# Optimization experiments

Measured on AMD Instinct MI355X. Metric: run time of the kernel, lower is better.

Reference implementation:

```python
"""One inference step (1 trunk layer) of a hybrid decoder: Griffin-style parallel
mLSTM (xLSTM matrix memory) + Mamba-2 SSD branches with learned per-channel sigmoid
merge gates, wrapped by a macaron pair of half-step SwiGLU FFNs, RMSNorm pre-norm,
adaLN shift/scale/gate conditioning from a per-sequence vector c, final RMSNorm.

Inputs:
  x_prompt (BATCH, SEQ, D_MODEL), x_sample (DEC_BATCH, DEC_SEQ, D_MODEL)
  c_prompt (BATCH, D_MODEL), c_sample (DEC_BATCH, D_MODEL)
  state_mlstm_C    (DEPTH, DEC_BATCH, M_HEADS, M_QK, M_V)   stabilised matrix memory
  state_mlstm_n    (DEPTH, DEC_BATCH, M_HEADS, M_QK)         stabilised normaliser
  state_mlstm_m    (DEPTH, DEC_BATCH, M_HEADS)               running-max stabiliser
  state_mlstm_conv (DEPTH, DEC_BATCH, CONV_W-1, 2*M_QK_W)    last q/k pre-conv rows
  state_ssm        (DEPTH, DEC_BATCH, S_HEADS, S_HEADDIM, S_STATE)
  state_ssm_conv   (DEPTH, DEC_BATCH, CONV_W-1, S_CONV_CH)   last x/B/C pre-conv rows
  followed by the per-layer weights (leading DEPTH axis) and final_norm (D_MODEL,).
Returns the tuple
  (y_prompt (BATCH,SEQ,D), y_sample (DEC_BATCH,DEC_SEQ,D),
   prompt states: C, n, m, mlstm_conv, ssm, ssm_conv  (leading DEPTH, BATCH),
   sample states: C, n, m, mlstm_conv, ssm, ssm_conv  (leading DEPTH, DEC_BATCH))
in the layouts of the state inputs above.
"""
import math
import jax, jax.numpy as jnp
from jax import lax
import numpy as np

D_MODEL = 1024
BATCH = 8
SEQ = 2048
DEPTH = 1
DEC_BATCH = 128
DEC_SEQ = 8

M_HEADS = 4
M_V = (2 * D_MODEL) // M_HEADS
M_QK = M_V // 2
M_QK_W = M_HEADS * M_QK
M_V_W = M_HEADS * M_V
S_INNER = 2 * D_MODEL
S_HEADDIM = 64
S_HEADS = S_INNER // S_HEADDIM
S_GROUPS = 4
S_HPG = S_HEADS // S_GROUPS
S_STATE = 128
S_CONV_CH = S_INNER + 2 * S_GROUPS * S_STATE
CONV_W = 4
D_FF = 2816
CHUNK = 128
EPS = 1e-6
N_MOD = 9
SPLITS = (M_QK_W, M_QK_W, M_V_W, M_V_W, M_HEADS, M_HEADS, S_INNER, S_CONV_CH, S_HEADS, D_MODEL, D_MODEL)
IN_W = 2 * M_QK_W + 2 * M_V_W + 2 * M_HEADS + S_INNER + S_CONV_CH + S_HEADS + 2 * D_MODEL


def _rmsnorm(x, g):
    x32 = x.astype(jnp.float32)
    y = x32 * lax.rsqrt(jnp.mean(x32 * x32, axis=-1, keepdims=True) + EPS)
    return (y * g.astype(jnp.float32)).astype(x.dtype)


def _modulate(xn, shift, scale):
    return xn * (1.0 + scale[:, None, :]) + shift[:, None, :]


def _swiglu(u, w1, w3, w2):
    return (jax.nn.silu(u @ w1) * (u @ w3)) @ w2


def _split_cols(a):
    idx = np.cumsum(np.array(SPLITS))[:-1].tolist()
    return jnp.split(a, idx, axis=-1)


def _causal_conv(x, buf, w, b):
    T = x.shape[1]
    xp = jnp.concatenate([buf, x], axis=1)
    out = xp[:, 0:T] * w[0]
    for j in range(1, CONV_W):
        out = out + xp[:, j:j + T] * w[j]
    return out + b, xp[:, -(CONV_W - 1):]


def _to_chunks(a, L):
    B, T = a.shape[0], a.shape[1]
    return jnp.moveaxis(a.reshape((B, T // L, L) + a.shape[2:]), 1, 0)


def _from_chunks(a):
    a = jnp.moveaxis(a, 0, 1)
    return a.reshape((a.shape[0], a.shape[1] * a.shape[2]) + a.shape[3:])


def _mlstm(q, k, v, i_pre, f_pre, C0, n0, m0):
    '''Stabilised mLSTM, chunkwise form identical to the per-token recurrence.
    q,k (B,T,H,DK), v (B,T,H,DV), gates (B,T,H); state C (B,H,DK,DV), n (B,H,DK), m (B,H).'''
    T = q.shape[1]
    L = math.gcd(T, CHUNK)
    f32 = jnp.float32
    q = q.astype(f32)
    k = k.astype(f32) * (M_QK ** -0.5)
    v = v.astype(f32)
    ig = i_pre.astype(f32)
    lf = jax.nn.log_sigmoid(f_pre.astype(f32))
    mask = jnp.tril(jnp.ones((L, L), dtype=bool))[None, :, :, None]

    def step(carry, inp):
        C, n, m = carry
        qc, kc, vc, ic, lfc = inp
        b = jnp.cumsum(lfc, axis=1)
        dmat = jnp.where(mask, b[:, :, None, :] - b[:, None, :, :] + ic[:, None, :, :], -jnp.inf)
        inter = b + m[:, None, :]
        mt = jnp.maximum(inter, jnp.max(dmat, axis=2))
        w_tok = jnp.exp(dmat - mt[:, :, None, :])
        w_st = jnp.exp(inter - mt)
        s = jnp.einsum('bthd,bshd->btsh', qc, kc) * w_tok
        num = jnp.einsum('btsh,bshv->bthv', s, vc) + w_st[..., None] * jnp.einsum('bthd,bhdv->bthv', qc, C)
        den = jnp.sum(s, axis=2) + w_st * jnp.einsum('bthd,bhd->bth', qc, n)
        h = num / jnp.maximum(jnp.abs(den), jnp.exp(-mt))[..., None]
        m_new = mt[:, -1]
        b_last = b[:, -1]
        ws = jnp.exp(b_last[:, None, :] - b + ic - m_new[:, None, :])
        decay = jnp.exp(b_last + m - m_new)
        C_new = decay[..., None, None] * C + jnp.einsum('bsh,bshd,bshv->bhdv', ws, kc, vc)
        n_new = decay[..., None] * n + jnp.einsum('bsh,bshd->bhd', ws, kc)
        return (C_new, n_new, m_new), h

    xs = (_to_chunks(q, L), _to_chunks(k, L), _to_chunks(v, L), _to_chunks(ig, L), _to_chunks(lf, L))
    (C1, n1, m1), h = lax.scan(step, (C0.astype(f32), n0.astype(f32), m0.astype(f32)), xs)
    return _from_chunks(h), C1, n1, m1


def _ssd(x, dt, A, Bm, Cm, h0):
    '''Mamba-2 SSD, chunked scan identical to h_t = exp(dt A) h_{t-1} + dt B_t x_t, y_t = C_t h_t.
    x (B,T,G,E,P), dt (B,T,G,E), A (G,E), Bm/Cm (B,T,G,N), h0 (B,G,E,P,N).'''
    T = x.shape[1]
    L = math.gcd(T, CHUNK)
    mask = jnp.tril(jnp.ones((L, L), dtype=bool))[None, :, :, None, None]

    def step(h, inp):
        xc, dtc, bc, cc = inp
        cum = jnp.cumsum(dtc * A, axis=1)
        lmat = jnp.exp(jnp.where(mask, cum[:, :, None] - cum[:, None, :], -jnp.inf))
        xdt = xc * dtc[..., None]
        cb = jnp.einsum('btgn,bsgn->btsg', cc, bc)
        y = (jnp.einsum('btsg,btsge,bsgep->btgep', cb, lmat, xdt)
             + jnp.exp(cum)[..., None] * jnp.einsum('btgn,bgepn->btgep', cc, h))
        decay = jnp.exp(cum[:, -1:] - cum)
        h_new = (jnp.exp(cum[:, -1])[..., None, None] * h
                 + jnp.einsum('bsgn,bsge,bsgep->bgepn', bc, decay, xdt))
        return h_new, y

    xs = (_to_chunks(x, L), _to_chunks(dt, L), _to_chunks(Bm, L), _to_chunks(Cm, L))
    h1, y = lax.scan(step, h0, xs)
    return _from_chunks(y), h1


def _layer(x, c, st, p):
    C0, n0, m0, mconv0, ssm0, sconv0 = st
    Bsz, T, _ = x.shape
    f32 = jnp.float32
    mod = jax.nn.silu(c) @ p['ada_w'] + p['ada_b']
    sh1, sc1, g1, sh2, sc2, g2, sh3, sc3, g3 = jnp.split(mod, N_MOD, axis=-1)
    u = _modulate(_rmsnorm(x, p['norm_ff1']), sh1, sc1)
    x = x + 0.5 * g1[:, None, :] * _swiglu(u, p['ff1_w1'], p['ff1_w3'], p['ff1_w2'])
    u = _modulate(_rmsnorm(x, p['norm_mix']), sh2, sc2)
    mq, mk, mv, mo, mi, mf, z, xbc, dtp, ga, gb = _split_cols(u @ p['w_in'])
    qk, mconv1 = _causal_conv(jnp.concatenate([mq, mk], axis=-1), mconv0, p['m_conv_w'], p['m_conv_b'])
    qk = jax.nn.silu(qk)
    q = qk[..., :M_QK_W].reshape(Bsz, T, M_HEADS, M_QK)
    k = qk[..., M_QK_W:].reshape(Bsz, T, M_HEADS, M_QK)
    v = mv.reshape(Bsz, T, M_HEADS, M_V)
    i_pre = mi + p['m_if_b'][:M_HEADS]
    f_pre = mf + p['m_if_b'][M_HEADS:]
    hm, C1, n1, m1 = _mlstm(q, k, v, i_pre, f_pre, C0, n0, m0)
    mu = jnp.mean(hm, axis=-1, keepdims=True)
    var = jnp.mean(jnp.square(hm - mu), axis=-1, keepdims=True)
    hm = (hm - mu) * lax.rsqrt(var + EPS) * p['m_head_g'].astype(f32).reshape(M_HEADS, M_V)
    hm = hm * jax.nn.sigmoid(mo.astype(f32)).reshape(Bsz, T, M_HEADS, M_V)
    ya = hm.reshape(Bsz, T, M_V_W).astype(x.dtype) @ p['w_pa']
    xbc, sconv1 = _causal_conv(xbc, sconv0, p['s_conv_w'], p['s_conv_b'])
    xbc = jax.nn.silu(xbc).astype(f32)
    xs = xbc[..., :S_INNER].reshape(Bsz, T, S_GROUPS, S_HPG, S_HEADDIM)
    Bm = xbc[..., S_INNER:S_INNER + S_GROUPS * S_STATE].reshape(Bsz, T, S_GROUPS, S_STATE)
    Cm = xbc[..., S_INNER + S_GROUPS * S_STATE:].reshape(Bsz, T, S_GROUPS, S_STATE)
    dt = jax.nn.softplus((dtp + p['s_dt_bias']).astype(f32)).reshape(Bsz, T, S_GROUPS, S_HPG)
    A = -jnp.exp(p['s_A_log'].astype(f32)).reshape(S_GROUPS, S_HPG)
    h0 = ssm0.astype(f32).reshape(Bsz, S_GROUPS, S_HPG, S_HEADDIM, S_STATE)
    ys, h1 = _ssd(xs, dt, A, Bm, Cm, h0)
    ys = ys + p['s_D'].astype(f32).reshape(S_GROUPS, S_HPG)[..., None] * xs
    gated = ys.reshape(Bsz, T, S_INNER) * jax.nn.silu(z.astype(f32))
    gg = gated.reshape(Bsz, T, S_GROUPS, S_INNER // S_GROUPS)
    gg = gg * lax.rsqrt(jnp.mean(gg * gg, axis=-1, keepdims=True) + EPS)
    gated = gg.reshape(Bsz, T, S_INNER) * p['s_norm_g'].astype(f32)
    yb = gated.astype(x.dtype) @ p['w_pb']
    ssm1 = h1.reshape(Bsz, S_HEADS, S_HEADDIM, S_STATE)
    merged = jax.nn.sigmoid(ga) * ya + jax.nn.sigmoid(gb) * yb
    x = x + g2[:, None, :] * (merged @ p['w_out'])
    u = _modulate(_rmsnorm(x, p['norm_ff2']), sh3, sc3)
    x = x + 0.5 * g3[:, None, :] * _swiglu(u, p['ff2_w1'], p['ff2_w3'], p['ff2_w2'])
    return x, (C1, n1, m1, mconv1, ssm1, sconv1)


def setup_inputs(seed: int = 0) -> dict:
    key = jax.random.key(seed)
    ks = iter(jax.random.split(key, 48))
    f32 = jnp.float32

    def nrm(shape, scale):
        return jax.random.normal(next(ks), shape, f32) * scale

    def gain(shape):
        return 1.0 + nrm(shape, 0.05)

    D = D_MODEL
    dt0 = jnp.exp(jax.random.uniform(next(ks), (DEPTH, S_HEADS), f32, math.log(1e-3), math.log(1e-1)))
    f_bias = jnp.linspace(3.0, 6.0, M_HEADS, dtype=f32)[None, :] + nrm((DEPTH, M_HEADS), 0.1)
    return {
        'x_prompt': nrm((BATCH, SEQ, D), 1.0),
        'x_sample': nrm((DEC_BATCH, DEC_SEQ, D), 1.0),
        'c_prompt': nrm((BATCH, D), 1.0),
        'c_sample': nrm((DEC_BATCH, D), 1.0),
        'state_mlstm_C': nrm((DEPTH, DEC_BATCH, M_HEADS, M_QK, M_V), M_QK ** -0.5),
        'state_mlstm_n': nrm((DEPTH, DEC_BATCH, M_HEADS, M_QK), M_QK ** -0.5),
        'state_mlstm_m': nrm((DEPTH, DEC_BATCH, M_HEADS), 0.5),
        'state_mlstm_conv': nrm((DEPTH, DEC_BATCH, CONV_W - 1, 2 * M_QK_W), 1.0),
        'state_ssm': nrm((DEPTH, DEC_BATCH, S_HEADS, S_HEADDIM, S_STATE), 0.1),
        'state_ssm_conv': nrm((DEPTH, DEC_BATCH, CONV_W - 1, S_CONV_CH), 1.0),
        'ada_w': nrm((DEPTH, D, N_MOD * D), 0.5 * D ** -0.5),
        'ada_b': nrm((DEPTH, N_MOD * D), 0.02),
        'norm_ff1': gain((DEPTH, D)),
        'ff1_w1': nrm((DEPTH, D, D_FF), D ** -0.5),
        'ff1_w3': nrm((DEPTH, D, D_FF), D ** -0.5),
        'ff1_w2': nrm((DEPTH, D_FF, D), D_FF ** -0.5),
        'norm_mix': gain((DEPTH, D)),
        'w_in': nrm((DEPTH, D, IN_W), D ** -0.5),
        'm_conv_w': nrm((DEPTH, CONV_W, 2 * M_QK_W), CONV_W ** -0.5),
        'm_conv_b': nrm((DEPTH, 2 * M_QK_W), 0.02),
        'm_if_b': jnp.concatenate([nrm((DEPTH, M_HEADS), 0.1), f_bias], axis=-1),
        'm_head_g': gain((DEPTH, M_V_W)),
        'w_pa': nrm((DEPTH, M_V_W, D), M_V_W ** -0.5),
        's_conv_w': nrm((DEPTH, CONV_W, S_CONV_CH), CONV_W ** -0.5),
        's_conv_b': nrm((DEPTH, S_CONV_CH), 0.02),
        's_dt_bias': dt0 + jnp.log(-jnp.expm1(-dt0)),
        's_A_log': jnp.log(jax.random.uniform(next(ks), (DEPTH, S_HEADS), f32, 1.0, 16.0)),
        's_D': 1.0 + nrm((DEPTH, S_HEADS), 0.1),
        's_norm_g': gain((DEPTH, S_INNER)),
        'w_pb': nrm((DEPTH, S_INNER, D), S_INNER ** -0.5),
        'w_out': nrm((DEPTH, D, D), D ** -0.5),
        'norm_ff2': gain((DEPTH, D)),
        'ff2_w1': nrm((DEPTH, D, D_FF), D ** -0.5),
        'ff2_w3': nrm((DEPTH, D, D_FF), D ** -0.5),
        'ff2_w2': nrm((DEPTH, D_FF, D), D_FF ** -0.5),
        'final_norm': gain((D,)),
    }


def reference(x_prompt, x_sample, c_prompt, c_sample, state_mlstm_C, state_mlstm_n, state_mlstm_m,
              state_mlstm_conv, state_ssm, state_ssm_conv, ada_w, ada_b, norm_ff1, ff1_w1, ff1_w3,
              ff1_w2, norm_mix, w_in, m_conv_w, m_conv_b, m_if_b, m_head_g, w_pa, s_conv_w, s_conv_b,
              s_dt_bias, s_A_log, s_D, s_norm_g, w_pb, w_out, norm_ff2, ff2_w1, ff2_w3, ff2_w2,
              final_norm):
    f32 = jnp.float32
    Bp = x_prompt.shape[0]
    hp, hs = x_prompt, x_sample
    new_p, new_s = [], []
    for l in range(DEPTH):
        p = {'ada_w': ada_w[l], 'ada_b': ada_b[l], 'norm_ff1': norm_ff1[l], 'ff1_w1': ff1_w1[l],
             'ff1_w3': ff1_w3[l], 'ff1_w2': ff1_w2[l], 'norm_mix': norm_mix[l], 'w_in': w_in[l],
             'm_conv_w': m_conv_w[l], 'm_conv_b': m_conv_b[l], 'm_if_b': m_if_b[l],
             'm_head_g': m_head_g[l], 'w_pa': w_pa[l], 's_conv_w': s_conv_w[l],
             's_conv_b': s_conv_b[l], 's_dt_bias': s_dt_bias[l], 's_A_log': s_A_log[l],
             's_D': s_D[l], 's_norm_g': s_norm_g[l], 'w_pb': w_pb[l], 'w_out': w_out[l],
             'norm_ff2': norm_ff2[l], 'ff2_w1': ff2_w1[l], 'ff2_w3': ff2_w3[l], 'ff2_w2': ff2_w2[l]}
        st_p = (jnp.zeros((Bp, M_HEADS, M_QK, M_V), f32),
                jnp.zeros((Bp, M_HEADS, M_QK), f32),
                jnp.zeros((Bp, M_HEADS), f32),
                jnp.zeros((Bp, CONV_W - 1, 2 * M_QK_W), x_prompt.dtype),
                jnp.zeros((Bp, S_HEADS, S_HEADDIM, S_STATE), f32),
                jnp.zeros((Bp, CONV_W - 1, S_CONV_CH), x_prompt.dtype))
        st_s = (state_mlstm_C[l], state_mlstm_n[l], state_mlstm_m[l], state_mlstm_conv[l],
                state_ssm[l], state_ssm_conv[l])
        hp, sp = _layer(hp, c_prompt, st_p, p)
        hs, ss = _layer(hs, c_sample, st_s, p)
        new_p.append(sp)
        new_s.append(ss)
    y_prompt = _rmsnorm(hp, final_norm)
    y_sample = _rmsnorm(hs, final_norm)
    pC, pn, pm, pmc, pssm, psc = [jnp.stack([s[i] for s in new_p]) for i in range(6)]
    sC, sn, sm, smc, sssm, ssc = [jnp.stack([s[i] for s in new_s]) for i in range(6)]
    return (y_prompt, y_sample, pC, pn, pm, pmc, pssm, psc, sC, sn, sm, smc, sssm, ssc)
```

## Files before the change

### kernel.hip

```cpp
#include <hip/hip_runtime.h>
#include <hip/hip_cooperative_groups.h>
#include <cstdio>
#include <cstdint>
namespace cg = cooperative_groups;

#ifndef MK_LAUNCH_PER_PHASE
#define MK_LAUNCH_PER_PHASE 0
#endif

constexpr int DM = 1024, SEQ = 2048, NBP = 8, NBS = 128, TS = 8;
constexpr int MP = NBP * SEQ, MS = NBS * TS, MT = MP + MS, NBID = NBP + NBS;
constexpr int DFF = 2816, NMOD = 9 * DM;
constexpr int ZP = 13568;
constexpr int ZQ = 0, ZK = 1024, ZV = 2048, ZO = 4096, ZZ = 6144, ZX = 8192, ZGA = 11264, ZGB = 12288, ZG = 13312;
constexpr float EPS = 1e-6f;
constexpr int NTHREADS = 512;

constexpr size_t MiB = 1u << 20;
constexpr size_t WS_CTL = 0;
constexpr size_t WS_WUP1 = 1 * MiB;
constexpr size_t WS_WDN1 = WS_WUP1 + 11 * MiB;
constexpr size_t WS_WUP2 = WS_WDN1 + 6 * MiB;
constexpr size_t WS_WDN2 = WS_WUP2 + 11 * MiB;
constexpr size_t WS_WIN = WS_WDN2 + 6 * MiB;
constexpr size_t WS_WPA = WS_WIN + 27 * MiB;
constexpr size_t WS_WPB = WS_WPA + 4 * MiB;
constexpr size_t WS_WOUT = WS_WPB + 4 * MiB;
constexpr size_t WS_MOD = WS_WOUT + 2 * MiB;
constexpr size_t WS_U = WS_MOD + 5 * MiB;
constexpr size_t WS_H = WS_U + 34 * MiB;
constexpr size_t WS_X1 = WS_H + 94 * MiB;
constexpr size_t WS_ZIN = WS_X1 + 68 * MiB;
constexpr size_t WS_GATES = WS_ZIN + 451 * MiB;
constexpr size_t WS_YS = WS_GATES + 5 * MiB;
constexpr size_t WS_DEN = WS_YS + 68 * MiB;
constexpr size_t WS_HA = WS_DEN + 1 * MiB;
constexpr size_t WS_HB = WS_HA + 68 * MiB;
constexpr size_t WS_CV = WS_HA;
constexpr size_t WS_XS = WS_CV + 170 * MiB;
constexpr size_t WS_U2 = WS_ZIN;
constexpr size_t WS_FDN1 = WS_XS + 4 * MiB;
constexpr size_t WS_FDN2 = WS_FDN1 + 6 * MiB;
constexpr size_t WS_FPA = WS_FDN2 + 6 * MiB;
constexpr size_t WS_FPB = WS_FPA + 4 * MiB;
constexpr size_t WS_FOUT = WS_FPB + 4 * MiB;
constexpr size_t WS_FG = WS_FOUT + 2 * MiB;
constexpr size_t WS_SC = WS_FG + 1 * MiB;
constexpr size_t WS_END = WS_SC + 1 * MiB;
constexpr int CW_CNT = 4096, CNT_STRIDE = 5120;
constexpr size_t WS_NUM = WS_H;
constexpr size_t WS_TMP = WS_YS;
static_assert(WS_END <= 1024 * MiB, "workspace map");

#define LAS __attribute__((address_space(3)))
typedef unsigned short bf16_t;
typedef short bf16x8 __attribute__((ext_vector_type(8)));
typedef short s16x4 __attribute__((ext_vector_type(4)));
typedef float f32x4 __attribute__((ext_vector_type(4)));
typedef float f32x2 __attribute__((ext_vector_type(2)));
typedef unsigned u32x4 __attribute__((ext_vector_type(4)));
typedef int v8i_t __attribute__((ext_vector_type(8)));
typedef unsigned u32x2 __attribute__((ext_vector_type(2)));

typedef __bf16 bf16x2_t __attribute__((ext_vector_type(2)));
__device__ __forceinline__ unsigned cvt_pk_bf16(float lo, float hi) { const bf16x2_t v = {(__bf16)lo, (__bf16)hi}; return __builtin_bit_cast(unsigned, v); }
__device__ __forceinline__ float bf2f(unsigned short b) { return __uint_as_float(((unsigned)b) << 16); }
__device__ __forceinline__ float bflo(unsigned w) { return __uint_as_float(w << 16); }
__device__ __forceinline__ float bfhi(unsigned w) { return __uint_as_float(w & 0xffff0000u); }
constexpr float F8_SA = 8.0f, F8_SW = 1024.0f, F8_INV = 1.0f / (8.0f * 1024.0f);
__device__ __forceinline__ float f8c(float x) { return fminf(fmaxf(x, -448.0f), 448.0f); }
__device__ __forceinline__ unsigned pack4_fp8(float a, float b, float c, float d, float s) {
    int w = 0; w = __builtin_amdgcn_cvt_pk_fp8_f32(f8c(a * s), f8c(b * s), w, false); w = __builtin_amdgcn_cvt_pk_fp8_f32(f8c(c * s), f8c(d * s), w, true); return (unsigned)w; }
__device__ __forceinline__ float fast_exp(float x) { return __builtin_amdgcn_exp2f(x * 1.4426950408889634f); }
__device__ __forceinline__ float sigmoidf_(float x) { return __builtin_amdgcn_rcpf(1.0f + fast_exp(-x)); }
__device__ __forceinline__ float siluf_(float x) { return x * sigmoidf_(x); }
__device__ __forceinline__ u32x4 pack8(const float (&v)[8], float s) {
    u32x4 w; w.x = cvt_pk_bf16(v[0] * s, v[1] * s); w.y = cvt_pk_bf16(v[2] * s, v[3] * s); w.z = cvt_pk_bf16(v[4] * s, v[5] * s); w.w = cvt_pk_bf16(v[6] * s, v[7] * s); return w;
}
__device__ __forceinline__ u32x2 pack4(const f32x4 v) { u32x2 w; w.x = cvt_pk_bf16(v[0], v[1]); w.y = cvt_pk_bf16(v[2], v[3]); return w; }
__device__ __forceinline__ void unpack8(const u32x4 v, float (&x)[8]) { x[0] = bflo(v.x); x[1] = bfhi(v.x); x[2] = bflo(v.y); x[3] = bfhi(v.y); x[4] = bflo(v.z); x[5] = bfhi(v.z); x[6] = bflo(v.w); x[7] = bfhi(v.w); }
__device__ __forceinline__ size_t fo_index(int r, int k, int K) { return ((size_t)((r >> 4) * (K >> 5) + (k >> 5))) * 512 + (size_t)((((r & 15) + 16 * ((k >> 3) & 3)) << 3) + (k & 7)); }
__device__ __forceinline__ float wave_scan_add(float v) {
    v += __builtin_bit_cast(float, __builtin_amdgcn_update_dpp(0, __builtin_bit_cast(int, v), 0x111, 0xf, 0xf, true));
    v += __builtin_bit_cast(float, __builtin_amdgcn_update_dpp(0, __builtin_bit_cast(int, v), 0x112, 0xf, 0xf, true));
    v += __builtin_bit_cast(float, __builtin_amdgcn_update_dpp(0, __builtin_bit_cast(int, v), 0x114, 0xf, 0xf, true));
    v += __builtin_bit_cast(float, __builtin_amdgcn_update_dpp(0, __builtin_bit_cast(int, v), 0x118, 0xf, 0xf, true));
    v += __builtin_bit_cast(float, __builtin_amdgcn_update_dpp(0, __builtin_bit_cast(int, v), 0x142, 0xa, 0xf, true));
    v += __builtin_bit_cast(float, __builtin_amdgcn_update_dpp(0, __builtin_bit_cast(int, v), 0x143, 0xc, 0xf, true));
    return v;
}
__device__ __forceinline__ float wave_scan_max(float v) {
    const int ninf = (int)0xff800000u;
    v = fmaxf(v, __builtin_bit_cast(float, __builtin_amdgcn_update_dpp(ninf, __builtin_bit_cast(int, v), 0x111, 0xf, 0xf, false)));
    v = fmaxf(v, __builtin_bit_cast(float, __builtin_amdgcn_update_dpp(ninf, __builtin_bit_cast(int, v), 0x112, 0xf, 0xf, false)));
    v = fmaxf(v, __builtin_bit_cast(float, __builtin_amdgcn_update_dpp(ninf, __builtin_bit_cast(int, v), 0x114, 0xf, 0xf, false)));
    v = fmaxf(v, __builtin_bit_cast(float, __builtin_amdgcn_update_dpp(ninf, __builtin_bit_cast(int, v), 0x118, 0xf, 0xf, false)));
    v = fmaxf(v, __builtin_bit_cast(float, __builtin_amdgcn_update_dpp(ninf, __builtin_bit_cast(int, v), 0x142, 0xa, 0xf, false)));
    v = fmaxf(v, __builtin_bit_cast(float, __builtin_amdgcn_update_dpp(ninf, __builtin_bit_cast(int, v), 0x143, 0xc, 0xf, false)));
    return v;
}
__device__ __forceinline__ float wave_sum(float v) { return __builtin_bit_cast(float, __builtin_amdgcn_readlane(__builtin_bit_cast(int, wave_scan_add(v)), 63)); }

struct Params {
    const float* in[36];
    float* out;
    unsigned char* ws;
    int ph_lo, ph_hi, itm, pad;
};

namespace pg8 {
constexpr int BM = 256, BK = 64, HALF = 128, HTB = HALF * BK * 2, STAGE_BYTES = 8 * HTB, NXCD = 8, WGM = 8;
__host__ __device__ __forceinline__ int lds_byte(int r, int c) { const int st = (r >> 4) * 2 + (c >> 5), rr = r & 15, cc = c & 31, ob = rr * 64 + cc * 2; return st * 1024 + (ob ^ (((ob >> 9) & 1) << 5)); }
__host__ __device__ __forceinline__ void stage_rc(int b, int& R, int& C) { const int st = b / 1024, sb = b % 1024, swz = sb ^ (((sb >> 9) & 1) << 5); R = (st >> 1) * 16 + swz / 64; C = (st & 1) * 32 + (swz % 64) / 2; }
__host__ __device__ __forceinline__ int perm32(int rho) { const int n = rho >> 4, i = rho & 15; return 8 * (i >> 2) + 4 * n + (i & 3); }

struct Unit { int pm, pn, w; };
struct Gemm { const bf16_t* A0; const bf16_t* A1; const bf16_t* B0; const bf16_t* B1; int K; };
typedef unsigned u32x8_t __attribute__((ext_vector_type(8)));
__device__ __forceinline__ v8i_t cat8(const bf16x8 x0, const bf16x8 x1) { const u32x4 l = __builtin_bit_cast(u32x4, x0), h = __builtin_bit_cast(u32x4, x1); const u32x8_t c = __builtin_shufflevector(l, h, 0, 1, 2, 3, 4, 5, 6, 7); return __builtin_bit_cast(v8i_t, c); }

struct OrderSample { int c;
    __device__ bool next(int i, Unit& u) const { if (i > 0 || c >= 208) return false; const int x = c & 7, j = c >> 3; u.pm = 64 + (x >> 1); u.pn = (x & 1) * 26 + j; u.w = 0; return true; } };
struct OrderPrompt { int c;
    __device__ bool next(int i, Unit& u) const { const int x = c & 7, j = c >> 3; int q; if (j < 24) { if (i >= 17) return false; q = i * 24 + j; } else { if (i >= 1) return false; q = 408 + (j - 24); }
        u.pm = 8 * x + (q & 7); u.pn = q >> 3; u.w = 0; return true; } };
struct Order {
    int nM, nN, nwg, G, c, dual;
    __device__ void init(int M, int N, int G_, int c_, int dual_) { nM = M / BM; nN = N / BM; nwg = nM * nN; G = G_; c = c_; dual = dual_; }
    __device__ void init_from(int M, int N, int G_, int c_, int first, int lim) { nM = M / BM; nN = N / BM; nwg = lim; G = G_; c = first + c_; dual = 0; }
    __device__ bool next(int i, Unit& u) const {
        const int ti = dual ? (i >> 1) : i;
        const long L = (long)ti * G + c; if (L >= nwg) return false;
        int wgid = (int)L; { const int tot = nM * nN, q = tot / NXCD, r = tot % NXCD, xcd = wgid % NXCD, off = wgid / NXCD; wgid = (xcd < r ? xcd * (q + 1) : r * (q + 1) + (xcd - r) * q) + off; }
        const int nig = WGM * nN, gid = wgid / nig, fm = gid * WGM, gsz = (nM - fm) < WGM ? (nM - fm) : WGM;
        u.pm = fm + ((wgid % nig) % gsz); u.pn = (wgid % nig) / gsz; u.w = dual ? (i & 1) : 0; return true;
    }
};

template <class Epi, bool ALIGN_EPI = true, class Ord = Order, bool FP8 = false>
__device__ __forceinline__ void gemm_phase(LAS unsigned char* lds, const Gemm g, const Ord& S, const Epi E) {
    const int tid = threadIdx.x, wid = __builtin_amdgcn_readfirstlane(tid >> 6), lane = tid & 63, wr = wid >> 2, wc = wid & 3, fr = lane & 15, fq = lane >> 4;
    const int K = g.K, nt = K / BK;
    unsigned voffA[2], voffB[2];
#pragma unroll
    for (int i = 0; i < 2; ++i) { int R, C; stage_rc(tid * 16 + i * 8192, R, C); const int Rb = Epi::PERM ? ((R & ~31) + perm32(R & 31)) : R;
        voffA[i] = (unsigned)(R * K + C) * 2u; voffB[i] = (unsigned)(Rb * K + C) * 2u; }
    const size_t kstep = (size_t)(BK * 2);
    const size_t hstep = (size_t)HALF * K * 2;
    const size_t tstep = 2 * hstep;
    const unsigned ldsw = (unsigned)wid * 1024u;
    const int aoff = lds_byte(wr * 64 + fr, fq * 8), boff = lds_byte(wc * 32 + fr, fq * 8);
#define PG8_SA(b, h) (((b) * 2 + (h)) * HTB)
#define PG8_SB(b, h) ((4 + (b) * 2 + (h)) * HTB)
#define PG8_STAGE(bufoff, gbase, voff) do { _Pragma("unroll") for (int _i = 0; _i < 2; ++_i) \
        __builtin_amdgcn_global_load_lds((const unsigned*)((const char*)(gbase) + (voff)[_i]), (LAS unsigned*)(lds + (bufoff) + ldsw + _i * 8192), 16, 0, 0); } while (0)
#define PG8_LDA(dst, b, h) do { _Pragma("unroll") for (int m = 0; m < 4; ++m) _Pragma("unroll") for (int k = 0; k < 2; ++k) dst[m][k] = *(const LAS bf16x8*)(lds + PG8_SA(b, h) + aoff + m * 2048 + k * 1024); } while (0)
#define PG8_LDB(dst, b, h) do { _Pragma("unroll") for (int n = 0; n < 2; ++n) _Pragma("unroll") for (int k = 0; k < 2; ++k) dst[n][k] = *(const LAS bf16x8*)(lds + PG8_SB(b, h) + boff + n * 2048 + k * 1024); } while (0)
#define PG8_CAT8(x0, x1) cat8((x0), (x1))
#define PG8_MMA(ai, bj, At, Bt) do { __builtin_amdgcn_s_setprio(1); _Pragma("unroll") for (int m = 0; m < 4; ++m) _Pragma("unroll") for (int n = 0; n < 2; ++n) { \
        if constexpr (FP8) { const v8i_t b8_ = PG8_CAT8(Bt[n][0], Bt[n][1]), a8_ = PG8_CAT8(At[m][0], At[m][1]); \
            asm volatile("v_mfma_scale_f32_16x16x128_f8f6f4 %0, %1, %2, %0, %3, %3 op_sel_hi:[0,0,0]" : "+v"(acc[ai][bj][m][n]) : "v"(b8_), "v"(a8_), "v"(f8one)); } \
        else { _Pragma("unroll") for (int k = 0; k < 2; ++k) acc[ai][bj][m][n] = __builtin_amdgcn_mfma_f32_16x16x32_bf16(Bt[n][k], At[m][k], acc[ai][bj][m][n], 0, 0, 0); } } __builtin_amdgcn_s_setprio(0); } while (0)
#define PG8_WAIT_V(n) asm volatile("s_waitcnt vmcnt(" #n ")" ::: "memory")
#define PG8_WAIT_L(n) asm volatile("s_waitcnt lgkmcnt(" #n ")" ::: "memory")
#define PG8_BAR __builtin_amdgcn_s_barrier()
#define PG8_SCHED __builtin_amdgcn_sched_barrier(0)
    Unit cur, nxt; int ui = 0;
    if (!S.next(0, cur)) return;
    const int f8one = 0x7F7F7F7F;
    f32x4 acc[2][2][4][2];
#pragma unroll
    for (int a = 0; a < 2; ++a)
#pragma unroll
        for (int b = 0; b < 2; ++b)
#pragma unroll
            for (int m = 0; m < 4; ++m)
#pragma unroll
                for (int n = 0; n < 2; ++n) acc[a][b][m][n] = (f32x4){0.f, 0.f, 0.f, 0.f};
    bf16x8 At[4][2], B0[2][2], B1[2][2];
    const char* cA = (const char*)(cur.w ? g.A1 : g.A0) + (size_t)cur.pm * tstep; const char* cB = (const char*)(cur.w ? g.B1 : g.B0) + (size_t)cur.pn * tstep;
    PG8_STAGE(PG8_SB(0, 0), cB, voffB); PG8_STAGE(PG8_SB(0, 1), cB + hstep, voffB); PG8_STAGE(PG8_SA(0, 0), cA, voffA); PG8_STAGE(PG8_SA(0, 1), cA + hstep, voffA);
    if (wr == 1) PG8_BAR;
    PG8_WAIT_V(2); PG8_BAR;
    PG8_STAGE(PG8_SB(1, 0), cB + kstep, voffB); PG8_STAGE(PG8_SA(1, 0), cA + kstep, voffA); PG8_STAGE(PG8_SB(1, 1), cB + hstep + kstep, voffB);
    PG8_WAIT_V(6); PG8_BAR;
    for (;;) {
        const bool has_next = S.next(ui + 1, nxt);
        const char* nA = has_next ? (const char*)(nxt.w ? g.A1 : g.A0) + (size_t)nxt.pm * tstep : cA; const char* nB = has_next ? (const char*)(nxt.w ? g.B1 : g.B0) + (size_t)nxt.pn * tstep : cB;
        for (int t = 0; t < nt; t += 2) {
            const bool last = (t == nt - 2);
            const char* a1 = cA + (size_t)(t + 1) * kstep;
            const char* a2 = last ? nA : cA + (size_t)(t + 2) * kstep; const char* b2 = last ? nB : cB + (size_t)(t + 2) * kstep;
            const char* a3 = a2 + kstep; const char* b3 = b2 + kstep;
            PG8_LDB(B0, 0, 0); PG8_LDB(B1, 0, 1); PG8_SCHED; PG8_LDA(At, 0, 0); PG8_STAGE(PG8_SA(1, 1), a1 + hstep, voffA);
            PG8_WAIT_V(8); PG8_WAIT_L(0); PG8_BAR; PG8_MMA(0, 0, At, B0); PG8_MMA(0, 1, At, B1); PG8_BAR; PG8_SCHED;
            PG8_LDA(At, 0, 1); PG8_STAGE(PG8_SB(0, 0), b2, voffB); PG8_STAGE(PG8_SB(0, 1), b2 + hstep, voffB); PG8_STAGE(PG8_SA(0, 0), a2, voffA);
            PG8_WAIT_V(8); PG8_WAIT_L(0); PG8_BAR; PG8_MMA(1, 0, At, B0); PG8_MMA(1, 1, At, B1); PG8_BAR; PG8_SCHED;
            PG8_LDB(B0, 1, 0); PG8_LDB(B1, 1, 1); PG8_SCHED; PG8_LDA(At, 1, 0); PG8_STAGE(PG8_SA(0, 1), a2 + hstep, voffA);
            PG8_WAIT_V(8); PG8_WAIT_L(0); PG8_BAR; PG8_MMA(0, 0, At, B0); PG8_MMA(0, 1, At, B1); PG8_BAR; PG8_SCHED;
            PG8_LDA(At, 1, 1); PG8_STAGE(PG8_SB(1, 0), b3, voffB); PG8_STAGE(PG8_SB(1, 1), b3 + hstep, voffB); PG8_STAGE(PG8_SA(1, 0), a3, voffA);
            PG8_WAIT_V(8); PG8_WAIT_L(0); PG8_BAR; PG8_MMA(1, 0, At, B0); PG8_MMA(1, 1, At, B1); PG8_BAR; PG8_SCHED;
        }
        if constexpr (ALIGN_EPI) { if (wr == 0) PG8_BAR; }
        if constexpr (FP8) asm volatile("s_nop 15\n\ts_nop 15" ::: "memory");
        if constexpr (!Epi::AFTER_DRAIN) E(acc, cur, wr, wc, fr, fq);
        if (!has_next) break;
#pragma unroll
        for (int a = 0; a < 2; ++a)
#pragma unroll
            for (int b = 0; b < 2; ++b)
#pragma unroll
                for (int m = 0; m < 4; ++m)
#pragma unroll
                    for (int n = 0; n < 2; ++n) acc[a][b][m][n] = (f32x4){0.f, 0.f, 0.f, 0.f};
        cur = nxt; cA = nA; cB = nB; ++ui;
        if constexpr (ALIGN_EPI) { if (wr == 1) PG8_BAR; }
    }
    PG8_WAIT_V(0);
    if constexpr (!ALIGN_EPI) { if (wr == 0) PG8_BAR; }
    PG8_BAR;
    if constexpr (Epi::AFTER_DRAIN) E.fused(acc, cur, wr, wc, fr, fq, lds, wid, lane);
#undef PG8_SA
#undef PG8_SB
#undef PG8_STAGE
#undef PG8_LDA
#undef PG8_LDB
#undef PG8_MMA
#undef PG8_WAIT_V
#undef PG8_WAIT_L
#undef PG8_BAR
#undef PG8_SCHED
}

__device__ __forceinline__ int bid_of_row(int row) { return row < MP ? (row >> 11) : (NBP + ((row - MP) >> 3)); }

struct EpiSwiGLU {
    static constexpr bool PERM = true, AFTER_DRAIN = false;
    bf16_t* H; float inv;
    __device__ __forceinline__ void operator()(const f32x4 (&acc)[2][2][4][2], const Unit& u, int wr, int wc, int fr, int fq) const {
        const int row0 = u.pm * BM + wr * 64 + fr, hc0 = u.pn * 128 + wc * 32 + 8 * fq; const float inv_ = inv;
#pragma unroll
        for (int ai = 0; ai < 2; ++ai)
#pragma unroll
            for (int m = 0; m < 4; ++m) { const f32x4 a0 = acc[ai][0][m][0] * inv_, a1 = acc[ai][0][m][1] * inv_, b0 = acc[ai][1][m][0] * inv_, b1 = acc[ai][1][m][1] * inv_;
                u32x4 w; w.x = cvt_pk_bf16(siluf_(a0[0]) * b0[0], siluf_(a0[1]) * b0[1]); w.y = cvt_pk_bf16(siluf_(a0[2]) * b0[2], siluf_(a0[3]) * b0[3]);
                w.z = cvt_pk_bf16(siluf_(a1[0]) * b1[0], siluf_(a1[1]) * b1[1]); w.w = cvt_pk_bf16(siluf_(a1[2]) * b1[2], siluf_(a1[3]) * b1[3]);
                const int row = row0 + ai * HALF + m * 16;
                if (u.pm < MP / BM) *(u32x2*)((unsigned char*)H + (size_t)row * DFF + hc0) = (u32x2){pack4_fp8(siluf_(a0[0]) * b0[0], siluf_(a0[1]) * b0[1], siluf_(a0[2]) * b0[2], siluf_(a0[3]) * b0[3], F8_SA), pack4_fp8(siluf_(a1[0]) * b1[0], siluf_(a1[1]) * b1[1], siluf_(a1[2]) * b1[2], siluf_(a1[3]) * b1[3], F8_SA)};
                else *(u32x4*)(H + (size_t)MP * DFF + fo_index(row - MP, hc0, DFF)) = w; }
    }
};
struct EpiResid {
    static constexpr bool PERM = false, AFTER_DRAIN = false;
    const float* xin_p; const float* xin_s; float* out; const float* gmod; float coef;
    __device__ __forceinline__ void operator()(const f32x4 (&acc)[2][2][4][2], const Unit& u, int wr, int wc, int fr, int fq) const {
        const int row0 = u.pm * BM + wr * 64 + fr, col0 = u.pn * BM + wc * 32 + 4 * fq;
#pragma unroll
        for (int ai = 0; ai < 2; ++ai)
#pragma unroll
            for (int m = 0; m < 4; ++m) { const int row = row0 + ai * HALF + m * 16;
                const float* xr = (row < MP ? xin_p + (size_t)row * DM : xin_s + (size_t)(row - MP) * DM) + col0;
                const float* gr = gmod + (size_t)bid_of_row(row) * NMOD + col0; float* orow = out + (size_t)row * DM + col0;
#pragma unroll
                for (int bj = 0; bj < 2; ++bj)
#pragma unroll
                    for (int n = 0; n < 2; ++n) { const int o = bj * HALF + n * 16; const f32x4 xv = *(const f32x4*)(xr + o), gv = *(const f32x4*)(gr + o);
                        *(f32x4*)(orow + o) = xv + coef * gv * acc[ai][bj][m][n]; } }
    }
};

__device__ __forceinline__ void panel_wait(unsigned* cnt, unsigned need) {
    unsigned spins = 0;
    while ((unsigned)__builtin_amdgcn_readfirstlane(__hip_atomic_load(cnt, __ATOMIC_RELAXED, __HIP_MEMORY_SCOPE_AGENT)) < need) { if (++spins > (1u << 20)) break; __builtin_amdgcn_s_sleep(2); }
    __builtin_amdgcn_fence(__ATOMIC_ACQUIRE, "agent");
}
template <bool FINAL>
struct EpiResidNorm {
    static constexpr bool PERM = true, AFTER_DRAIN = true;
    const float* xin; float* Xout; const float* gmod; const float* gw; const float* shmod; const float* scmod; bf16_t* Uout; float* Yout; float* XS; unsigned* cnt; float coef; int pad_;
    __device__ __forceinline__ void fused(f32x4 (&acc)[2][2][4][2], const Unit& u, int wr, int wc, int fr, int fq, LAS unsigned char* lds, int wid, int lane) const {
        LAS float* P = (LAS float*)lds; LAS float* S = (LAS float*)(lds + 4096);
        const float* const xin_ = xin; float* const Xout_ = Xout; const float* const gmod_ = gmod; const float coef_ = coef; const float* const gw_ = gw; const float* const shmod_ = shmod; const float* const scmod_ = scmod;
        bf16_t* const Uout_ = Uout; float* const Yout_ = Yout; float* const XS_ = XS; unsigned* const cnt_ = cnt;
        const int b = u.pm >> 3, col0 = u.pn * BM + wc * 32 + 8 * fq, rowt = wr * 64 + fr;
        { f32x4 gv[2][2];
#pragma unroll
          for (int bj = 0; bj < 2; ++bj)
#pragma unroll
              for (int n = 0; n < 2; ++n) gv[bj][n] = coef_ * *(const f32x4*)(gmod_ + (size_t)b * NMOD + col0 + bj * HALF + n * 4);
#pragma unroll
          for (int ai = 0; ai < 2; ++ai)
#pragma unroll
              for (int m = 0; m < 4; ++m) { const int rt = rowt + ai * HALF + m * 16; const float* xr = xin_ + (size_t)(u.pm * BM + rt) * DM + col0; float ss = 0.f;
#pragma unroll
                  for (int bj = 0; bj < 2; ++bj)
#pragma unroll
                      for (int n = 0; n < 2; ++n) { const f32x4 x = *(const f32x4*)(xr + bj * HALF + n * 4) + gv[bj][n] * acc[ai][bj][m][n]; acc[ai][bj][m][n] = x; ss += (x[0] * x[0] + x[1] * x[1]) + (x[2] * x[2] + x[3] * x[3]); }
                  ss += __shfl_xor(ss, 16); ss += __shfl_xor(ss, 32);
                  if (fq == 0) P[rt * 4 + wc] = ss;
                  asm volatile("" ::: "memory"); } }
        __syncthreads();
        const int r32 = wid * 32 + (lane & 31); float* slot = XS_ + (size_t)(u.pm * BM + r32) * 16;
        if (lane < 32) { const f32x4 pp = *(const LAS f32x4*)(P + r32 * 4); __hip_atomic_store(slot + u.pn, (pp[0] + pp[1]) + (pp[2] + pp[3]), __ATOMIC_RELAXED, __HIP_MEMORY_SCOPE_AGENT); }
        asm volatile("s_waitcnt vmcnt(0)" ::: "memory");
        if (lane == 0) __hip_atomic_fetch_add(cnt_ + 64 * u.pm, 1u, __ATOMIC_RELAXED, __HIP_MEMORY_SCOPE_AGENT);
        if (wid == 0) panel_wait(cnt_ + 64 * u.pm, 32u);
        asm volatile("s_waitcnt vmcnt(0) lgkmcnt(0)" ::: "memory");
        __syncthreads();
        if (lane < 32) { float tot = 0.f;
#pragma unroll
            for (int t = 0; t < 4; ++t) tot += __hip_atomic_load(slot + t, __ATOMIC_RELAXED, __HIP_MEMORY_SCOPE_AGENT);
            S[r32] = 1.0f / sqrtf(tot * (1.0f / DM) + EPS); }
        __syncthreads();
        f32x4 fac[2][2], shv[2][2];
#pragma unroll
        for (int bj = 0; bj < 2; ++bj)
#pragma unroll
            for (int n = 0; n < 2; ++n) { const int c = col0 + bj * HALF + n * 4; fac[bj][n] = *(const f32x4*)(gw_ + c);
                if constexpr (!FINAL) { fac[bj][n] = fac[bj][n] * (1.0f + *(const f32x4*)(scmod_ + (size_t)b * NMOD + c)); shv[bj][n] = *(const f32x4*)(shmod_ + (size_t)b * NMOD + c); } }
#pragma unroll
        for (int ai = 0; ai < 2; ++ai)
#pragma unroll
            for (int m = 0; m < 4; ++m) { const int rt = rowt + ai * HALF + m * 16; const size_t off = (size_t)(u.pm * BM + rt) * DM + col0; const float r = S[rt];
#pragma unroll
                for (int bj = 0; bj < 2; ++bj) { const f32x4 x0 = acc[ai][bj][m][0], x1 = acc[ai][bj][m][1]; const int o = bj * HALF;
                    if constexpr (FINAL) { *(f32x4*)(Yout_ + off + o) = x0 * r * fac[bj][0]; *(f32x4*)(Yout_ + off + o + 4) = x1 * r * fac[bj][1]; }
                    else { *(f32x4*)(Xout_ + off + o) = x0; *(f32x4*)(Xout_ + off + o + 4) = x1;
                        const f32x4 y0 = x0 * r * fac[bj][0] + shv[bj][0], y1 = x1 * r * fac[bj][1] + shv[bj][1];
                        if (pad_) *(u32x2*)((unsigned char*)Uout_ + off + o) = (u32x2){pack4_fp8(y0[0], y0[1], y0[2], y0[3], F8_SA), pack4_fp8(y1[0], y1[1], y1[2], y1[3], F8_SA)};
                        else { const u32x2 w0 = pack4(y0), w1 = pack4(y1); *(u32x4*)(Uout_ + off + o) = (u32x4){w0.x, w0.y, w1.x, w1.y}; } } } }
    }
};
struct EpiZin {
    static constexpr bool PERM = true, AFTER_DRAIN = false;
    bf16_t* Z; float* gates;
    __device__ __forceinline__ void operator()(const f32x4 (&acc)[2][2][4][2], const Unit& u, int wr, int wc, int fr, int fq) const {
        const int row0 = u.pm * BM + wr * 64 + fr;
        {
            const int col0 = u.pn * BM + wc * 32 + 8 * fq;
#pragma unroll
            for (int ai = 0; ai < 2; ++ai)
#pragma unroll
                for (int m = 0; m < 4; ++m) { bf16_t* rp = Z + (size_t)(row0 + ai * HALF + m * 16) * ZP + col0;
#pragma unroll
                    for (int bj = 0; bj < 2; ++bj) { const f32x4 v0 = acc[ai][bj][m][0], v1 = acc[ai][bj][m][1];
                        u32x4 w; w.x = cvt_pk_bf16(v0[0], v0[1]); w.y = cvt_pk_bf16(v0[2], v0[3]); w.z = cvt_pk_bf16(v1[0], v1[1]); w.w = cvt_pk_bf16(v1[2], v1[3]);
                        *(u32x4*)(rp + bj * HALF) = w; } }
        }
    }
};
struct EpiMerge {
    static constexpr bool PERM = true, AFTER_DRAIN = false;
    const bf16_t* Z; float* tmp; bf16_t* U; float inv;
    __device__ __forceinline__ void operator()(const f32x4 (&acc)[2][2][4][2], const Unit& u, int wr, int wc, int fr, int fq) const {
        const int row0 = u.pm * BM + wr * 64 + fr, col0 = u.pn * BM + wc * 32 + 8 * fq;
        const int zoff = u.w ? ZGB : ZGA; const float inv_ = inv; bf16_t* const part = (bf16_t*)tmp;
#pragma unroll
        for (int ai = 0; ai < 2; ++ai)
#pragma unroll
            for (int m = 0; m < 4; ++m) { const int row = row0 + ai * HALF + m * 16;
#pragma unroll
                for (int bj = 0; bj < 2; ++bj) { const int c = col0 + bj * HALF;
                    const u32x4 gz = *(const u32x4*)(Z + (size_t)row * ZP + zoff + c);
                    f32x4 s0, s1; s0[0] = sigmoidf_(bflo(gz.x)); s0[1] = sigmoidf_(bfhi(gz.x)); s0[2] = sigmoidf_(bflo(gz.y)); s0[3] = sigmoidf_(bfhi(gz.y));
                    s1[0] = sigmoidf_(bflo(gz.z)); s1[1] = sigmoidf_(bfhi(gz.z)); s1[2] = sigmoidf_(bflo(gz.w)); s1[3] = sigmoidf_(bfhi(gz.w));
                    f32x4 v0 = s0 * (acc[ai][bj][m][0] * inv_), v1 = s1 * (acc[ai][bj][m][1] * inv_);
                    u32x4* pp = (u32x4*)(part + (size_t)row * DM + c);
                    if (u.w == 0) { u32x4 w; w.x = cvt_pk_bf16(v0[0], v0[1]); w.y = cvt_pk_bf16(v0[2], v0[3]); w.z = cvt_pk_bf16(v1[0], v1[1]); w.w = cvt_pk_bf16(v1[2], v1[3]); *pp = w; }
                    else { const u32x4 pv = *pp; v0[0] += bflo(pv.x); v0[1] += bfhi(pv.x); v0[2] += bflo(pv.y); v0[3] += bfhi(pv.y); v1[0] += bflo(pv.z); v1[1] += bfhi(pv.z); v1[2] += bflo(pv.w); v1[3] += bfhi(pv.w);
                        *(u32x2*)((unsigned char*)U + (size_t)row * DM + c) = (u32x2){pack4_fp8(v0[0], v0[1], v0[2], v0[3], F8_SA), pack4_fp8(v1[0], v1[1], v1[2], v1[3], F8_SA)}; } } }
    }
};
}


struct Frame {
    LAS unsigned char* lds;
    int tid, lane, wave, G, bx;
    float* out; unsigned char* ws;
};
constexpr int PTAB_OFF = 147072;
__device__ __forceinline__ const float* pin_ld(const Frame& F, const int k) {
    const volatile LAS unsigned* T = (const volatile LAS unsigned*)(F.lds + PTAB_OFF);
    const unsigned lo = (unsigned)__builtin_amdgcn_readfirstlane((int)T[2 * k]), hi = (unsigned)__builtin_amdgcn_readfirstlane((int)T[2 * k + 1]);
    return (const float*)(((uint64_t)hi << 32) | (uint64_t)lo);
}
#define PIN(k) pin_ld(F, (k))

template <int KTOT, bool FOA, bool FOB>
__device__ __forceinline__ void small_gemm_partials(LAS unsigned char* lds, const bf16_t* A, const bf16_t* Bt, int wave, int lane) {
    const int fr = lane & 15, fq = lane >> 4; constexpr int NKS = KTOT / 256; const int T0 = wave * NKS;
    const bf16_t* ap = A + (size_t)fr * KTOT + 8 * fq; const bf16_t* bp = Bt + (size_t)fr * KTOT + 8 * fq;
    f32x4 acc[4][4];
#pragma unroll
    for (int i = 0; i < 4; ++i)
#pragma unroll
        for (int j = 0; j < 4; ++j) acc[i][j] = (f32x4){0.f, 0.f, 0.f, 0.f};
    bf16x8 a[4][4], b[4][4];
#define SG_LOAD(slot, t) do { const int T_ = T0 + (t), ko_ = 32 * T_; _Pragma("unroll") for (int i = 0; i < 4; ++i) { \
        if constexpr (FOA) a[slot][i] = *(const bf16x8*)(A + ((size_t)(i * (KTOT / 32) + T_)) * 512 + 8 * lane); else a[slot][i] = *(const bf16x8*)(ap + (size_t)(16 * i) * KTOT + ko_); \
        if constexpr (FOB) b[slot][i] = *(const bf16x8*)(Bt + ((size_t)(i * (KTOT / 32) + T_)) * 512 + 8 * lane); else b[slot][i] = *(const bf16x8*)(bp + (size_t)(16 * i) * KTOT + ko_); } } while (0)
#pragma unroll
    for (int t = 0; t < 4 && t < NKS; ++t) SG_LOAD(t, t);
    __builtin_amdgcn_sched_barrier(0);
#pragma unroll
    for (int t = 0; t < NKS; ++t) {
#pragma unroll
        for (int tn = 0; tn < 4; ++tn)
#pragma unroll
            for (int tm = 0; tm < 4; ++tm) acc[tn][tm] = __builtin_amdgcn_mfma_f32_16x16x32_bf16(b[t & 3][tn], a[t & 3][tm], acc[tn][tm], 0, 0, 0);
        __builtin_amdgcn_sched_barrier(0);
        if (t + 4 < NKS) { SG_LOAD(t & 3, t + 4); __builtin_amdgcn_sched_barrier(0); } }
#undef SG_LOAD
    LAS f32x4* PART = (LAS f32x4*)lds;
#pragma unroll
    for (int tn = 0; tn < 4; ++tn)
#pragma unroll
        for (int tm = 0; tm < 4; ++tm) PART[(wave * 16 + tn * 4 + tm) * 64 + lane] = acc[tn][tm];
}
__device__ __forceinline__ f32x4 small_gemm_sum(LAS unsigned char* lds, int tid, int j) {
    const LAS f32x4* PART = (const LAS f32x4*)lds; const int tile = 8 * j + (tid >> 6), ln = tid & 63; f32x4 sum = PART[tile * 64 + ln];
#pragma unroll
    for (int wv = 1; wv < 8; ++wv) sum += PART[(wv * 16 + tile) * 64 + ln];
    return sum;
}
template <int KTOT>
__device__ __forceinline__ void small_phase_resid(Frame& F, const bf16_t* A, const bf16_t* Bt, const float* xin_s, float* out, const float* gmod, float coef) {
    for (int st = F.bx; st < 256; st += F.G) { const int x = st & 7, j = st >> 3, sm = 4 * (x >> 1) + (j >> 3), sn = 8 * (x & 1) + (j & 7);
        __syncthreads();
        small_gemm_partials<KTOT, true, true>(F.lds, A + (size_t)(MP + 64 * sm) * KTOT, Bt + (size_t)(64 * sn) * KTOT, F.wave, F.lane);
        __syncthreads();
#pragma unroll
        for (int j = 0; j < 2; ++j) { const f32x4 v = small_gemm_sum(F.lds, F.tid, j); const int tile = 8 * j + (F.tid >> 6), tn = tile >> 2, tm = tile & 3;
            const int ms = 64 * sm + 16 * tm + (F.lane & 15), n = 64 * sn + 16 * tn + 4 * (F.lane >> 4), row = MP + ms;
            const f32x4 xv = *(const f32x4*)(xin_s + (size_t)ms * DM + n), gv = *(const f32x4*)(gmod + (size_t)pg8::bid_of_row(row) * NMOD + n);
            *(f32x4*)(out + (size_t)row * DM + n) = xv + coef * gv * v; } }
}
template <int KTOT, bool FINAL>
__device__ __forceinline__ void small_phase_resid_norm(Frame& F, const bf16_t* A, const bf16_t* Bt, const float* xin_s, float* Xout, const float* gmod, float coef,
                                                       const float* gw, const float* shmod, const float* scmod, bf16_t* Uout, float* Yout, float* XS, unsigned* cnt) {
    LAS float* P2 = (LAS float*)(F.lds + 131072); LAS float* S2 = (LAS float*)(F.lds + 131072 + 512);
    for (int st = F.bx; st < 256; st += F.G) { const int x = st & 7, j0 = st >> 3, sm = 4 * (x >> 1) + (j0 >> 3), sn = 8 * (x & 1) + (j0 & 7);
        __syncthreads();
        small_gemm_partials<KTOT, true, true>(F.lds, A + (size_t)(MP + 64 * sm) * KTOT, Bt + (size_t)(64 * sn) * KTOT, F.wave, F.lane);
        __syncthreads();
        const int fr = F.lane & 15, fq = F.lane >> 4, tm = F.wave & 3, rl = 16 * tm + fr, ms = 64 * sm + rl, row = MP + ms, bid = NBP + (ms >> 3);
        f32x4 xn[2]; float ss = 0.f;
#pragma unroll
        for (int j = 0; j < 2; ++j) { const int n = 64 * sn + 16 * (2 * j + (F.wave >> 2)) + 4 * fq;
            const f32x4 x4 = *(const f32x4*)(xin_s + (size_t)ms * DM + n) + coef * *(const f32x4*)(gmod + (size_t)bid * NMOD + n) * small_gemm_sum(F.lds, F.tid, j);
            xn[j] = x4; ss += (x4[0] * x4[0] + x4[1] * x4[1]) + (x4[2] * x4[2] + x4[3] * x4[3]); }
        ss += __shfl_xor(ss, 16); ss += __shfl_xor(ss, 32);
        if (fq == 0) P2[(F.wave >> 2) * 64 + rl] = ss;
        __syncthreads();
        float* slot = XS + (size_t)(MP + 64 * sm + F.lane) * 16;
        if (F.wave == 0) { __hip_atomic_store(slot + sn, P2[F.lane] + P2[64 + F.lane], __ATOMIC_RELAXED, __HIP_MEMORY_SCOPE_AGENT);
            asm volatile("s_waitcnt vmcnt(0)" ::: "memory");
            if (F.lane == 0) __hip_atomic_fetch_add(cnt + 64 * (64 + sm), 1u, __ATOMIC_RELAXED, __HIP_MEMORY_SCOPE_AGENT);
            pg8::panel_wait(cnt + 64 * (64 + sm), 16u);
            float tot = 0.f;
#pragma unroll
            for (int t = 0; t < 16; ++t) tot += __hip_atomic_load(slot + t, __ATOMIC_RELAXED, __HIP_MEMORY_SCOPE_AGENT);
            S2[F.lane] = 1.0f / sqrtf(tot * (1.0f / DM) + EPS); }
        __syncthreads();
        const float r = S2[rl];
#pragma unroll
        for (int j = 0; j < 2; ++j) { const int n = 64 * sn + 16 * (2 * j + (F.wave >> 2)) + 4 * fq; const f32x4 g4 = *(const f32x4*)(gw + n);
            if constexpr (FINAL) *(f32x4*)(Yout + (size_t)row * DM + n) = xn[j] * r * g4;
            else { *(f32x4*)(Xout + (size_t)row * DM + n) = xn[j];
                const f32x4 yq = xn[j] * r * g4 * (1.0f + *(const f32x4*)(scmod + (size_t)bid * NMOD + n)) + *(const f32x4*)(shmod + (size_t)bid * NMOD + n);
                if constexpr (KTOT == DM) *(unsigned*)((unsigned char*)Uout + (size_t)row * DM + n) = pack4_fp8(yq[0], yq[1], yq[2], yq[3], F8_SA);
                else *(u32x2*)(Uout + (size_t)row * DM + n) = pack4(yq); } } }
}
__device__ __forceinline__ void small_gates_tile(Frame& F, const bf16_t* U, const bf16_t* Wg, float* gates, const int st) {
    {
        __syncthreads();
        small_gemm_partials<DM, false, true>(F.lds, U + (size_t)(64 * st) * DM, Wg, F.wave, F.lane);
        __syncthreads();
#pragma unroll
        for (int j = 0; j < 2; ++j) { const f32x4 v = small_gemm_sum(F.lds, F.tid, j); const int tile = 8 * j + (F.tid >> 6), tn = tile >> 2, tm = tile & 3;
            *(f32x4*)(gates + (size_t)(64 * st + 16 * tm + (F.lane & 15)) * 64 + 16 * tn + 4 * (F.lane >> 4)) = v; } }
}
__device__ __forceinline__ void small_phase_merge(Frame& F, const bf16_t* HA, const bf16_t* HB, const bf16_t* WA, const bf16_t* WB, const bf16_t* Z, bf16_t* U) {
    for (int st = F.bx; st < 256; st += F.G) { const int x = st & 7, j = st >> 3, sm = 4 * (x >> 1) + (j >> 3), sn = 8 * (x & 1) + (j & 7); f32x4 va[2], vb[2];
        __syncthreads();
        small_gemm_partials<2048, true, true>(F.lds, HA + (size_t)(MP + 64 * sm) * 2048, WA + (size_t)(64 * sn) * 2048, F.wave, F.lane);
        __syncthreads();
        va[0] = small_gemm_sum(F.lds, F.tid, 0); va[1] = small_gemm_sum(F.lds, F.tid, 1);
        __syncthreads();
        small_gemm_partials<2048, true, true>(F.lds, HB + (size_t)(MP + 64 * sm) * 2048, WB + (size_t)(64 * sn) * 2048, F.wave, F.lane);
        __syncthreads();
        vb[0] = small_gemm_sum(F.lds, F.tid, 0); vb[1] = small_gemm_sum(F.lds, F.tid, 1);
#pragma unroll
        for (int j = 0; j < 2; ++j) { const int tile = 8 * j + (F.tid >> 6), tn = tile >> 2, tm = tile & 3;
            const int row = MP + 64 * sm + 16 * tm + (F.lane & 15), n = 64 * sn + 16 * tn + 4 * (F.lane >> 4);
            const u32x2 ga = *(const u32x2*)(Z + (size_t)row * ZP + ZGA + n), gb = *(const u32x2*)(Z + (size_t)row * ZP + ZGB + n);
            f32x4 o; o[0] = sigmoidf_(bflo(ga.x)) * va[j][0] + sigmoidf_(bflo(gb.x)) * vb[j][0]; o[1] = sigmoidf_(bfhi(ga.x)) * va[j][1] + sigmoidf_(bfhi(gb.x)) * vb[j][1];
            o[2] = sigmoidf_(bflo(ga.y)) * va[j][2] + sigmoidf_(bflo(gb.y)) * vb[j][2]; o[3] = sigmoidf_(bfhi(ga.y)) * va[j][3] + sigmoidf_(bfhi(gb.y)) * vb[j][3];
            *(u32x2*)(U + (size_t)MP * DM + fo_index(row - MP, n, DM)) = pack4(o); } }
}

#define GAS __attribute__((address_space(1)))
#define XB_TMO      128
#define XB_XCNT(j)  (256  + 64 * (j))
#define XB_XSUB(j)  (1280 + 64 * (j))
#define XB_XGEN(j)  (2304 + 64 * (j))
#define XB_TOP      3328
#define XB_TOPGEN   3392
#define XCD_BAR_WORDS 3456
#define XB_SPIN_CAP (1u << 22)
__device__ __forceinline__ unsigned xb_ld(unsigned* p)              { return __hip_atomic_load(p, __ATOMIC_RELAXED, __HIP_MEMORY_SCOPE_AGENT); }
__device__ __forceinline__ unsigned xb_add(unsigned* p, unsigned v) { return __hip_atomic_fetch_add(p, v, __ATOMIC_RELAXED, __HIP_MEMORY_SCOPE_AGENT); }
__device__ __forceinline__ unsigned xb_xcc_id() { return (unsigned)__builtin_amdgcn_s_getreg((3 << 11) | 20) & 0xFu; }
#define XB_SPIN(cond, bar) do { unsigned _sp = 0; while (cond) { __builtin_amdgcn_s_sleep(1); \
    if ((++_sp & 255u) == 0u) { if (xb_ld(&(bar)[XB_TMO])) break; if (_sp > XB_SPIN_CAP) { atomicAdd(&(bar)[XB_TMO], 1u); break; } } } } while (0)
struct XcdBarrier { unsigned* bar; unsigned x; volatile LAS unsigned* st; };
__device__ __forceinline__ XcdBarrier xcd_barrier_post(unsigned* bar, volatile LAS unsigned* st) {
    XcdBarrier b; b.bar = bar; b.x = xb_xcc_id(); b.st = st;
    if (threadIdx.x == 0) (void)xb_add(&bar[XB_XCNT(b.x)], 1u);
    return b;
}
__device__ __forceinline__ void xcd_barrier_complete(unsigned* bar, unsigned x, unsigned& nloc, unsigned& nx) {
    const unsigned G = gridDim.x * gridDim.y * gridDim.z;
    unsigned sum, cnt, mine, sp = 0u;
    for (;;) {
        sum = 0u; cnt = 0u; mine = 0u;
#pragma unroll
        for (unsigned j = 0; j < 16; ++j) { const unsigned c = xb_ld(&bar[XB_XCNT(j)]); sum += c; cnt += (c > 0u) ? 1u : 0u; mine = (j == x) ? c : mine; }
        if (sum == G) break;
        __builtin_amdgcn_s_sleep(1);
        if ((++sp & 255u) == 0u) { if (xb_ld(&bar[XB_TMO])) break; if (sp > XB_SPIN_CAP) { atomicAdd(&bar[XB_TMO], 1u); break; } }
    }
    nloc = mine > 0u ? mine : 1u; nx = cnt > 0u ? cnt : 1u;
}
__device__ __forceinline__ void xcd_barrier(const XcdBarrier& b) {
    asm volatile("s_waitcnt vmcnt(0)" ::: "memory");
    __syncthreads();
    if (threadIdx.x == 0) {
        unsigned* bar = b.bar;
        __builtin_amdgcn_s_waitcnt(0);
        unsigned nloc = b.st[0], nx = b.st[1];
        if (nloc == 0u) { xcd_barrier_complete(bar, b.x, nloc, nx); b.st[0] = nloc; b.st[1] = nx; }
        const unsigned old = xb_add(&bar[XB_XSUB(b.x)], 1u);
        const unsigned gen = old / nloc;
        if (old + 1u == (gen + 1u) * nloc) {
            __builtin_amdgcn_fence(__ATOMIC_RELEASE, "agent");
            asm volatile("s_waitcnt vmcnt(0)" ::: "memory");
            const unsigned og = xb_add(&bar[XB_TOP], 1u);
            const unsigned tg = og / nx;
            if (og + 1u == (tg + 1u) * nx) xb_add(&bar[XB_TOPGEN], 1u);
            else XB_SPIN(xb_ld(&bar[XB_TOPGEN]) == tg, bar);
            __builtin_amdgcn_fence(__ATOMIC_ACQUIRE, "agent");
            xb_add(&bar[XB_XGEN(b.x)], 1u);
            asm volatile("s_waitcnt vmcnt(0)" ::: "memory");
        } else {
            XB_SPIN(xb_ld(&bar[XB_XGEN(b.x)]) == gen, bar);
            __builtin_amdgcn_fence(__ATOMIC_ACQUIRE, "agent");
            asm volatile("s_waitcnt vmcnt(0)" ::: "memory");
        }
    }
    __syncthreads();
}


template <class SrcFn>
__device__ __forceinline__ void transpose_item(const SrcFn& src, int K, bf16_t* WT, LAS float* scr, int item, int lane, int nblk, bf16_t* WF = nullptr, int fo_row0 = 0) {
    const int kb = item / nblk, nb = item % nblk, k0 = 64 * kb, n0 = 32 * nb;
    const size_t stride = (size_t)src.stride(); const float* colp = src(n0 + (lane & 31));
    float tv[32];
#pragma unroll
    for (int i = 0; i < 32; ++i) { const int kk = 2 * i + (lane >> 5); tv[i] = colp ? colp[(size_t)(k0 + kk) * stride] : 0.f; }
#pragma unroll
    for (int i = 0; i < 32; ++i) { const int kk = 2 * i + (lane >> 5); scr[kk * 33 + (lane & 31)] = tv[i]; }
    asm volatile("s_waitcnt lgkmcnt(0)" ::: "memory");
    const int c = lane & 7;
#pragma unroll
    for (int j = 0; j < 4; ++j) { const int n = (lane >> 3) + 8 * j; const LAS float* s = scr + (8 * c) * 33 + n;
        if constexpr (SrcFn::F8) *(u32x2*)((unsigned char*)WT + (size_t)(n0 + n) * K + k0 + 8 * c) = (u32x2){pack4_fp8(s[0 * 33], s[1 * 33], s[2 * 33], s[3 * 33], F8_SW), pack4_fp8(s[4 * 33], s[5 * 33], s[6 * 33], s[7 * 33], F8_SW)};
        if constexpr (SrcFn::F8) { if (WF == nullptr) continue; }
        u32x4 o; o.x = cvt_pk_bf16(s[0 * 33], s[1 * 33]); o.y = cvt_pk_bf16(s[2 * 33], s[3 * 33]); o.z = cvt_pk_bf16(s[4 * 33], s[5 * 33]); o.w = cvt_pk_bf16(s[6 * 33], s[7 * 33]);
        if constexpr (!SrcFn::F8) *(u32x4*)(WT + (size_t)(n0 + n) * K + k0 + 8 * c) = o;
        if (WF != nullptr && n0 >= fo_row0) *(u32x4*)(WF + fo_index(n0 + n - fo_row0, k0 + 8 * c, K)) = o; }
    asm volatile("s_waitcnt lgkmcnt(0)" ::: "memory");
}
struct SrcPlain { static constexpr bool F8 = false; const float* W; int N; __device__ __forceinline__ int stride() const { return N; } __device__ __forceinline__ const float* operator()(int n) const { return W + n; } };
struct SrcPlain8 { static constexpr bool F8 = true; const float* W; int N; __device__ __forceinline__ int stride() const { return N; } __device__ __forceinline__ const float* operator()(int n) const { return W + n; } };
struct SrcUp { static constexpr bool F8 = true; const float* W1; const float* W3; __device__ __forceinline__ int stride() const { return DFF; } __device__ __forceinline__ const float* operator()(int n) const { const int T = n >> 8, i = n & 255; const uintptr_t a = (uintptr_t)W1, b = (uintptr_t)W3, msk = (uintptr_t)0 - (uintptr_t)(i >> 7);
        return (const float*)((a & ~msk) | (b & msk)) + 128 * T + (i & 127); } };
struct SrcWin { static constexpr bool F8 = false; const float* W; __device__ __forceinline__ int stride() const { return 13352; } __device__ __forceinline__ const float* operator()(int r) const { int o;
        if (r < 6144) o = r; else if (r < 8192) o = 6152 + (r - 6144); else if (r < 11264) o = 8200 + (r - 8192); else if (r < 13312) o = 11304 + (r - 11264);
        else if (r < 13320) o = 6144 + (r - 13312); else if (r < 13352) o = 11272 + (r - 13320); else return nullptr;
        return W + o; } };

template <int PPART>
__device__ __forceinline__ void phase_prep(Frame& F, const Params& p) {
    LAS float* scr = (LAS float*)(F.lds + F.wave * 16384);
    const int gw = (PPART == 0 ? F.bx : F.bx - 192) * 8 + F.wave, NGW = (PPART == 0 ? F.G : 64) * 8;
    bf16_t* wup1 = (bf16_t*)(F.ws + WS_WUP1); bf16_t* wdn1 = (bf16_t*)(F.ws + WS_WDN1); bf16_t* wup2 = (bf16_t*)(F.ws + WS_WUP2); bf16_t* wdn2 = (bf16_t*)(F.ws + WS_WDN2);
    bf16_t* win = (bf16_t*)(F.ws + WS_WIN); bf16_t* wpa = (bf16_t*)(F.ws + WS_WPA); bf16_t* wpb = (bf16_t*)(F.ws + WS_WPB); bf16_t* wout = (bf16_t*)(F.ws + WS_WOUT);
    constexpr int I_UP = (DM / 64) * (2 * DFF / 32), I_DN = (DFF / 64) * (DM / 32), I_IN = (DM / 64) * (ZP / 32), I_P = (2048 / 64) * (DM / 32), I_O = (DM / 64) * (DM / 32);
    constexpr int NITEMS = 2 * I_UP + 2 * I_DN + I_IN + 2 * I_P + I_O;
    for (int it = (PPART == 0 ? 0 : I_UP) + gw; it < (PPART == 0 ? I_UP : NITEMS); it += NGW) {
        int r = it;
        if (r < I_UP) { transpose_item(SrcUp{PIN(13), PIN(14)}, DM, wup1, scr, r, F.lane, 2 * DFF / 32); continue; } r -= I_UP;
        if (r < I_UP) { transpose_item(SrcUp{PIN(32), PIN(33)}, DM, wup2, scr, r, F.lane, 2 * DFF / 32); continue; } r -= I_UP;
        if (r < I_DN) { transpose_item(SrcPlain8{PIN(15), DM}, DFF, wdn1, scr, r, F.lane, DM / 32, (bf16_t*)(F.ws + WS_FDN1)); continue; } r -= I_DN;
        if (r < I_DN) { transpose_item(SrcPlain8{PIN(34), DM}, DFF, wdn2, scr, r, F.lane, DM / 32, (bf16_t*)(F.ws + WS_FDN2)); continue; } r -= I_DN;
        if (r < I_IN) { transpose_item(SrcWin{PIN(17)}, DM, win, scr, r, F.lane, ZP / 32, (bf16_t*)(F.ws + WS_FG), ZG); continue; } r -= I_IN;
        if (r < I_P) { transpose_item(SrcPlain8{PIN(22), DM}, 2048, wpa, scr, r, F.lane, DM / 32, (bf16_t*)(F.ws + WS_FPA)); continue; } r -= I_P;
        if (r < I_P) { transpose_item(SrcPlain8{PIN(29), DM}, 2048, wpb, scr, r, F.lane, DM / 32, (bf16_t*)(F.ws + WS_FPB)); continue; } r -= I_P;
        transpose_item(SrcPlain8{PIN(30), DM}, DM, wout, scr, r, F.lane, DM / 32, (bf16_t*)(F.ws + WS_FOUT));
    }
    __syncthreads();
}
__device__ __forceinline__ void phase_silu_c(Frame& F, const Params& p) {
    const int ch = F.bx * NTHREADS + F.tid;
    if (ch < 144 * 128) { const int r = ch >> 7, k = 8 * (ch & 127); float x[8];
        if (r < NBID) { const float* cr = (r < NBP ? PIN(2) + (size_t)r * DM : PIN(3) + (size_t)(r - NBP) * DM) + k; const f32x4 c0 = *(const f32x4*)cr, c1 = *(const f32x4*)(cr + 4);
#pragma unroll
            for (int e = 0; e < 4; ++e) { x[e] = siluf_(c0[e]); x[4 + e] = siluf_(c1[e]); } }
        else {
#pragma unroll
            for (int e = 0; e < 8; ++e) x[e] = 0.f; }
        *(u32x4*)((bf16_t*)(F.ws + WS_SC) + fo_index(r, k, DM)) = pack8(x, 1.0f); }
}
__device__ __forceinline__ void phase_adaln(Frame& F, const Params& p) {
    const float* ada_w = PIN(10); const float* ada_b = PIN(11); float* mod = (float*)(F.ws + WS_MOD); const bf16_t* SCF = (const bf16_t*)(F.ws + WS_SC);
    LAS f32x4* PART = (LAS f32x4*)F.lds;
    const int lane = F.lane, w = F.wave, fr = lane & 15, fq = lane >> 4;
    const int t0 = F.bx < 64 ? 3 * F.bx : 192 + 2 * (F.bx - 64), nT = F.bx < 64 ? 3 : 2;
    f32x4 acc[3][9];
#pragma unroll
    for (int t = 0; t < 3; ++t)
#pragma unroll
        for (int rt = 0; rt < 9; ++rt) acc[t][rt] = (f32x4){0.f, 0.f, 0.f, 0.f};
#pragma unroll 1
    for (int ks = 0; ks < 4; ++ks) {
        const int k0 = 128 * w + 32 * ks + 8 * fq, kb = 4 * w + ks;
        bf16x8 af[9];
#pragma unroll
        for (int rt = 0; rt < 9; ++rt) af[rt] = *(const bf16x8*)(SCF + ((size_t)(rt * (DM / 32) + kb)) * 512 + 8 * lane);
#pragma unroll
        for (int t = 0; t < 3; ++t) if (t < nT) {
            float wv[8];
#pragma unroll
            for (int j = 0; j < 8; ++j) wv[j] = ada_w[(size_t)(k0 + j) * NMOD + 16 * (t0 + t) + fr];
            bf16x8 bfr; { const u32x4 tt = pack8(wv, 1.0f); bfr = __builtin_bit_cast(bf16x8, tt); }
#pragma unroll
            for (int rt = 0; rt < 9; ++rt) acc[t][rt] = __builtin_amdgcn_mfma_f32_16x16x32_bf16(af[rt], bfr, acc[t][rt], 0, 0, 0); }
    }
#pragma unroll
    for (int t = 0; t < 3; ++t) if (t < nT) {
        __syncthreads();
#pragma unroll
        for (int rt = 0; rt < 9; ++rt) PART[(w * 9 + rt) * 64 + lane] = acc[t][rt];
        __syncthreads();
        for (int idx = F.tid; idx < 9 * 64; idx += NTHREADS) { const int rt = idx >> 6, ln = idx & 63; f32x4 sum = PART[rt * 64 + ln];
#pragma unroll
            for (int ww = 1; ww < 8; ++ww) sum += PART[(ww * 9 + rt) * 64 + ln];
            const int n = 16 * (t0 + t) + (ln & 15); const float bv = ada_b[n];
#pragma unroll
            for (int r = 0; r < 4; ++r) { const int row = 16 * rt + 4 * (ln >> 4) + r; if (row < NBID) mod[(size_t)row * NMOD + n] = sum[r] + bv; } } }
}

__device__ __forceinline__ void phase_norm_mod(Frame& F, const float* xp, const float* xs, const float* gw, int shoff, int scoff, bf16_t* U) {
    const float* mod = (const float*)(F.ws + WS_MOD);
    const int gwv = F.bx * 8 + F.wave, NGW = F.G * 8;
    f32x4 g[4];
#pragma unroll
    for (int j = 0; j < 4; ++j) g[j] = *(const f32x4*)(gw + 4 * F.lane + 256 * j);
    for (int m = gwv; m < MT; m += NGW) {
        const float* xr = m < MP ? xp + (size_t)m * DM : xs + (size_t)(m - MP) * DM;
        const float* mr = mod + (size_t)pg8::bid_of_row(m) * NMOD;
        f32x4 v[4]; float s = 0.f;
#pragma unroll
        for (int j = 0; j < 4; ++j) { v[j] = *(const f32x4*)(xr + 4 * F.lane + 256 * j); s += (v[j][0] * v[j][0] + v[j][1] * v[j][1]) + (v[j][2] * v[j][2] + v[j][3] * v[j][3]); }
        const float r = 1.0f / sqrtf(wave_sum(s) * (1.0f / DM) + EPS);
#pragma unroll
        for (int j = 0; j < 4; ++j) { const f32x4 sh = *(const f32x4*)(mr + shoff + 4 * F.lane + 256 * j), scv = *(const f32x4*)(mr + scoff + 4 * F.lane + 256 * j);
            const f32x4 o = (v[j] * r * g[j]) * (1.0f + scv) + sh;
            *(unsigned*)((unsigned char*)U + (size_t)m * DM + 4 * F.lane + 256 * j) = pack4_fp8(o[0], o[1], o[2], o[3], F8_SA); }
    }
}
__device__ __forceinline__ void phase_final_norm(Frame& F, float* Y, const float* gw) {
    const int gwv = F.bx * 8 + F.wave, NGW = F.G * 8;
    f32x4 g[4];
#pragma unroll
    for (int j = 0; j < 4; ++j) g[j] = *(const f32x4*)(gw + 4 * F.lane + 256 * j);
    for (int m = gwv; m < MT; m += NGW) {
        float* xr = Y + (size_t)m * DM;
        f32x4 v[4]; float s = 0.f;
#pragma unroll
        for (int j = 0; j < 4; ++j) { v[j] = *(const f32x4*)(xr + 4 * F.lane + 256 * j); s += (v[j][0] * v[j][0] + v[j][1] * v[j][1]) + (v[j][2] * v[j][2] + v[j][3] * v[j][3]); }
        const float r = 1.0f / sqrtf(wave_sum(s) * (1.0f / DM) + EPS);
#pragma unroll
        for (int j = 0; j < 4; ++j) *(f32x4*)(xr + 4 * F.lane + 256 * j) = v[j] * r * g[j];
    }
}

constexpr size_t O_Y = 0, O_PC = 17825792, O_PN = 22020096, O_PM = 22028288, O_PMC = 22028320, O_PSSM = 22077472, O_PSC = 24174624,
                 O_SC = 24248352, O_SN = 91357216, O_SM = 91488288, O_SMC = 91488800, O_SSSM = 92275232, O_SSC = 125829664, O_END = 127009312;
constexpr int CVP = 5120;

__device__ __forceinline__ bf16x8 frag_row(LAS unsigned char* base, int stride, int row0, int k0, int lane) {
    return *(const LAS bf16x8*)(base + (row0 + (lane & 15)) * stride + (k0 + 8 * (lane >> 4)) * 2);
}
__device__ __forceinline__ bf16x8 frag_tr(LAS unsigned char* base, int stride, int krow0, int col0, int lane) {
    const int g = lane >> 4, q = (lane & 15) >> 2, pp = lane & 3;
    LAS unsigned char* a = base + (krow0 + 8 * g + q) * stride + (col0 + 4 * pp) * 2;
    const s16x4 lo = __builtin_amdgcn_ds_read_tr16_b64_v4i16((LAS s16x4*)a);
    const s16x4 hi = __builtin_amdgcn_ds_read_tr16_b64_v4i16((LAS s16x4*)(a + 4 * stride));
    return (bf16x8){lo.x, lo.y, lo.z, lo.w, hi.x, hi.y, hi.z, hi.w};
}
#define MFMA16(a, b, c) __builtin_amdgcn_mfma_f32_16x16x32_bf16((a), (b), (c), 0, 0, 0)

__device__ __forceinline__ float fast_log1pexp_neg(float ax) { return __builtin_amdgcn_logf(1.0f + fast_exp(-ax)) * 0.6931471805599453f; }
__device__ __forceinline__ float logsigmoidf_(float x) { return fminf(x, 0.f) - log1pf(expf(-fabsf(x))); }
__device__ __forceinline__ float softplusf_(float x) { return fmaxf(x, 0.f) + log1pf(expf(-fabsf(x))); }

__device__ __forceinline__ void conv_item(Frame& F, const Params& p, const int it) {
    const bf16_t* Z = (const bf16_t*)(F.ws + WS_ZIN); bf16_t* CV = (bf16_t*)(F.ws + WS_CV);
    const int lane = F.lane;
    {
        int m0, tb, nrows, strip; const float* hist = nullptr;
        if (it < 5120) { const int b = it / 640, r = it % 640; strip = r % 10; tb = (r / 10) * 32; m0 = b * SEQ; nrows = 32; }
        else { const int j = it - 5120, bs = j / 10; strip = j % 10; tb = 0; m0 = MP + bs * TS; nrows = 8; hist = strip < 4 ? PIN(7) + (size_t)bs * 3 * 2048 : PIN(9) + (size_t)bs * 3 * 3072; }
        const bool isM = strip < 4;
        const int c = strip * 512 + 8 * lane, zc = isM ? c : ZX + (c - 2048), cc = isM ? c : c - 2048, cs = isM ? 2048 : 3072;
        const float* cw = isM ? PIN(18) : PIN(23); const float* cb = isM ? PIN(19) : PIN(24);
        const float scl = (strip == 2 || strip == 3) ? 0.0625f : 1.0f;
        float w[4][8], bb[8], x0[8], x1[8], x2[8];
#pragma unroll
        for (int j = 0; j < 4; ++j) { const f32x4 a = *(const f32x4*)(cw + (size_t)j * cs + cc), b = *(const f32x4*)(cw + (size_t)j * cs + cc + 4);
#pragma unroll
            for (int e = 0; e < 4; ++e) { w[j][e] = a[e]; w[j][4 + e] = b[e]; } }
        { const f32x4 a = *(const f32x4*)(cb + cc), b = *(const f32x4*)(cb + cc + 4);
#pragma unroll
            for (int e = 0; e < 4; ++e) { bb[e] = a[e]; bb[4 + e] = b[e]; } }
        if (tb > 0) { unpack8(*(const u32x4*)(Z + (size_t)(m0 + tb - 3) * ZP + zc), x0); unpack8(*(const u32x4*)(Z + (size_t)(m0 + tb - 2) * ZP + zc), x1); unpack8(*(const u32x4*)(Z + (size_t)(m0 + tb - 1) * ZP + zc), x2); }
        else if (hist != nullptr) {
#pragma unroll
            for (int e = 0; e < 8; ++e) { x0[e] = hist[cc + e]; x1[e] = hist[cs + cc + e]; x2[e] = hist[2 * cs + cc + e]; } }
        else {
#pragma unroll
            for (int e = 0; e < 8; ++e) { x0[e] = 0.f; x1[e] = 0.f; x2[e] = 0.f; } }
        for (int t = 0; t < nrows; t += 8) {
            u32x4 raw[8];
#pragma unroll
            for (int i = 0; i < 8; ++i) raw[i] = *(const u32x4*)(Z + (size_t)(m0 + tb + t + i) * ZP + zc);
#pragma unroll
            for (int i = 0; i < 8; ++i) { float x3[8], o[8]; unpack8(raw[i], x3);
#pragma unroll
                for (int e = 0; e < 8; ++e) { o[e] = siluf_(bb[e] + w[0][e] * x0[e] + w[1][e] * x1[e] + w[2][e] * x2[e] + w[3][e] * x3[e]); x0[e] = x1[e]; x1[e] = x2[e]; x2[e] = x3[e]; }
                *(u32x4*)(CV + (size_t)(m0 + tb + t + i) * CVP + c) = pack8(o, scl); }
        }
    }
}
constexpr int NS_EARLY = 64;
__device__ __forceinline__ void phase_conv(Frame& F, const Params& p) {
    const int gw = F.bx * 8 + F.wave, NGW = F.G * 8;
    for (int it = gw; it < 5120 + 1280 - 10 * NS_EARLY; it += NGW) conv_item(F, p, it < 5120 ? it : it + 10 * NS_EARLY);
}

constexpr int QSTR = 528, VSTR = 144;
constexpr int L_QS = 0, L_KS = 33792, L_CT = 67584, L_VS = 101376, L_VW = 110592, L_SB = 119808, L_SCAL = 129024, L_NST = 132096, L_QNP = 133120, L_DENP = 135168, L_NUMB = 135680;

__device__ __forceinline__ float mlstm_scan(float ipre, float fpre, int lane, float mstate, LAS float* sc) {
    const float lf = fminf(fpre, 0.f) - fast_log1pexp_neg(fabsf(fpre));
    const float b = wave_scan_add(lf);
    const float a = ipre - b;
    const float cm = wave_scan_max(a);
    const float A = fmaxf(mstate, cm);
    const float Alast = __shfl(A, 63), blast = __shfl(b, 63);
    sc[lane] = a; sc[64 + lane] = A; sc[128 + lane] = fast_exp(mstate - A); sc[192 + lane] = fast_exp(-(b + A)); sc[256 + lane] = fast_exp(a - Alast);
    if (lane == 0) sc[320] = fast_exp(mstate - Alast);
    return blast + Alast;
}

__device__ __forceinline__ void mlstm_prompt_item(Frame& F, const Params& p, const int b, const int h, const int vs) {
    LAS unsigned char* L = F.lds;
    const int tid = F.tid, lane = F.lane, w = F.wave, fr = lane & 15, fq = lane >> 4;
    const bf16_t* Z = (const bf16_t*)(F.ws + WS_ZIN); const bf16_t* CV = (const bf16_t*)(F.ws + WS_CV); const float* GT = (const float*)(F.ws + WS_GATES);
    bf16_t* NUM = (bf16_t*)(F.ws + WS_NUM); float* DEN = (float*)(F.ws + WS_DEN);
    const float ifbi = PIN(20)[h], ifbf = PIN(20)[4 + h];
    constexpr int nch = SEQ / 64; const int m0 = b * SEQ;
    LAS float* SC = (LAS float*)(L + L_SCAL); LAS unsigned char* NSTB = L + L_NST; LAS float* DENP = (LAS float*)(L + L_DENP);
    f32x4 cacc[2][4];
#pragma unroll
    for (int dt = 0; dt < 2; ++dt)
#pragma unroll
        for (int vi = 0; vi < 4; ++vi) cacc[dt][vi] = (f32x4){0.f, 0.f, 0.f, 0.f};
    f32x4 nacc[2] = {{0.f, 0.f, 0.f, 0.f}, {0.f, 0.f, 0.f, 0.f}};
    float mstate = 0.f;
    u32x4 pq[4], pk[4], pv; float gi = 0.f, gf = 0.f;
    const bf16_t* qsrc = CV + (size_t)(m0 + (tid >> 5)) * CVP + h * 256 + 8 * (tid & 31);
    const bf16_t* vsrc = Z + (size_t)(m0 + (tid >> 3)) * ZP + ZV + h * 512 + vs * 64 + 8 * (tid & 7);
    const float* gsrc = GT + (size_t)(m0 + lane) * 64 + h;
#define ML_LOAD(c) do { _Pragma("unroll") for (int i = 0; i < 4; ++i) { pq[i] = *(const u32x4*)(qsrc + (size_t)((c) * 64 + 16 * i) * CVP); pk[i] = *(const u32x4*)(qsrc + (size_t)((c) * 64 + 16 * i) * CVP + 1024); } \
        pv = *(const u32x4*)(vsrc + (size_t)((c) * 64) * ZP); if (w == 0) { gi = gsrc[(size_t)((c) * 64) * 64]; gf = gsrc[(size_t)((c) * 64) * 64 + 4]; } } while (0)
    u32x4 numst = {0u, 0u, 0u, 0u}; float denst = 0.f;
    bf16_t* numdst = NUM + (size_t)(m0 + (tid >> 3)) * 2048 + h * 512 + vs * 64 + 8 * (tid & 7);
#define ML_STORE(c) do { *(u32x4*)(numdst + (size_t)((c) * 64) * 2048) = numst; \
        if (vs == 0 && w < 4 && fq == 0) DEN[(size_t)(m0 + (c) * 64 + 16 * w + fr) * 4 + h] = denst; } while (0)
    ML_LOAD(0);
    __syncthreads();
#pragma unroll
    for (int dt = 0; dt < 2; ++dt)
#pragma unroll
        for (int vi = 0; vi < 4; ++vi) *(LAS u32x2*)(L + L_CT + (16 * vi + fr) * QSTR + (32 * w + 16 * dt + 4 * fq) * 2) = (u32x2){0u, 0u};
    if (tid < 128) *(LAS unsigned*)(NSTB + 4 * tid) = 0u;
    if (w == 0) mstate = mlstm_scan(gi + ifbi, gf + ifbf, lane, mstate, SC);
    __syncthreads();
    for (int c = 0; c < nch; ++c) {
        const int t0 = 64 * c; LAS float* sc = SC + (c & 1) * 384;
#pragma unroll
        for (int i = 0; i < 4; ++i) { const int v = tid + NTHREADS * i, row = v >> 5, c16 = v & 31; *(LAS u32x4*)(L + L_QS + row * QSTR + 16 * c16) = pq[i]; *(LAS u32x4*)(L + L_KS + row * QSTR + 16 * c16) = pk[i]; }
        { const int row = tid >> 3, c8 = tid & 7; *(LAS u32x4*)(L + L_VS + row * VSTR + 16 * c8) = pv; float x[8]; unpack8(pv, x); *(LAS u32x4*)(L + L_VW + row * VSTR + 16 * c8) = pack8(x, sc[256 + row]); }
        __syncthreads();
        if (c > 0) { ML_STORE(c - 1); }
        if (c + 1 < nch) ML_LOAD(c + 1);
        const int ti = w & 3, hf = w >> 2;
        bf16x8 qf[8];
#pragma unroll
        for (int k = 0; k < 8; ++k) qf[k] = frag_row(L + L_QS, QSTR, 16 * ti, 32 * k, lane);
        { f32x4 sacc[2] = {{0.f, 0.f, 0.f, 0.f}, {0.f, 0.f, 0.f, 0.f}};
#pragma unroll
          for (int j = 0; j < 2; ++j) { const int si = 2 * hf + j; if (si <= ti) {
#pragma unroll
                  for (int k = 0; k < 8; ++k) sacc[j] = MFMA16(frag_row(L + L_KS, QSTR, 16 * si, 32 * k, lane), qf[k], sacc[j]); } }
          const int t = 16 * ti + fr; const float At = sc[64 + t]; float dpart = 0.f;
#pragma unroll
          for (int j = 0; j < 2; ++j) { const int si = 2 * hf + j, s0 = 16 * si + 4 * fq; const f32x4 av = *(const LAS f32x4*)(sc + s0); f32x4 vv;
#pragma unroll
              for (int r = 0; r < 4; ++r) { const float wgt = (s0 + r <= t) ? fast_exp(av[r] - At) : 0.f; vv[r] = (si <= ti) ? sacc[j][r] * wgt : 0.f; dpart += vv[r]; }
              *(LAS u32x2*)(L + L_SB + t * VSTR + s0 * 2) = pack4(vv); }
          dpart += __shfl_xor(dpart, 16); dpart += __shfl_xor(dpart, 32);
          if (lane < 16) DENP[hf * 64 + 16 * ti + lane] = dpart; }
        __syncthreads();
        { f32x4 uacc[2] = {{0.f, 0.f, 0.f, 0.f}, {0.f, 0.f, 0.f, 0.f}};
#pragma unroll
          for (int j = 0; j < 2; ++j) { const int vi = 2 * hf + j;
#pragma unroll
              for (int k = 0; k < 8; ++k) uacc[j] = MFMA16(frag_row(L + L_CT, QSTR, 16 * vi, 32 * k, lane), qf[k], uacc[j]); }
          const float wst = sc[128 + 16 * ti + fr]; uacc[0] *= wst; uacc[1] *= wst;
#pragma unroll
          for (int ks = 0; ks < 2; ++ks) if (32 * ks <= 16 * ti + 15) { const bf16x8 sb = frag_row(L + L_SB, VSTR, 16 * ti, 32 * ks, lane);
#pragma unroll
              for (int j = 0; j < 2; ++j) uacc[j] = MFMA16(frag_tr(L + L_VS, VSTR, 32 * ks, 16 * (2 * hf + j), lane), sb, uacc[j]); }
#pragma unroll
          for (int j = 0; j < 2; ++j) *(LAS u32x2*)(L + L_NUMB + (16 * ti + fr) * VSTR + (16 * (2 * hf + j) + 4 * fq) * 2) = pack4(uacc[j]); }
        if (vs == 0 && hf == 0) {
            f32x4 qn = {0.f, 0.f, 0.f, 0.f};
#pragma unroll
            for (int k = 0; k < 8; ++k) { u32x4 nv = *(const LAS u32x4*)(NSTB + 64 * k + 16 * fq); if (fr != 0) nv = (u32x4){0u, 0u, 0u, 0u};
                qn = MFMA16(__builtin_bit_cast(bf16x8, nv), qf[k], qn); }
            const int t = 16 * ti + fr; const float den = DENP[t] + DENP[64 + t] + sc[128 + t] * qn[0];
            denst = fmaxf(fabsf(den), sc[192 + t]); }
        { const float decay = sc[320];
#pragma unroll
          for (int dt = 0; dt < 2; ++dt)
#pragma unroll
              for (int vi = 0; vi < 4; ++vi) cacc[dt][vi] *= decay;
#pragma unroll
          for (int ks = 0; ks < 2; ++ks) { bf16x8 ka[2];
#pragma unroll
              for (int dt = 0; dt < 2; ++dt) ka[dt] = frag_tr(L + L_KS, QSTR, 32 * ks, 32 * w + 16 * dt, lane);
#pragma unroll
              for (int vi = 0; vi < 4; ++vi) { const bf16x8 vb = frag_tr(L + L_VW, VSTR, 32 * ks, 16 * vi, lane);
#pragma unroll
                  for (int dt = 0; dt < 2; ++dt) cacc[dt][vi] = MFMA16(ka[dt], vb, cacc[dt][vi]); } }
          if (vs == 0) { nacc[0] *= decay; nacc[1] *= decay;
#pragma unroll
              for (int ks = 0; ks < 2; ++ks) { const f32x4 w0 = *(const LAS f32x4*)(sc + 256 + 32 * ks + 8 * fq), w1 = *(const LAS f32x4*)(sc + 256 + 32 * ks + 8 * fq + 4);
                  u32x4 wv; wv.x = cvt_pk_bf16(w0[0], w0[1]); wv.y = cvt_pk_bf16(w0[2], w0[3]); wv.z = cvt_pk_bf16(w1[0], w1[1]); wv.w = cvt_pk_bf16(w1[2], w1[3]);
                  if (fr != 0) wv = (u32x4){0u, 0u, 0u, 0u};
#pragma unroll
                  for (int dt = 0; dt < 2; ++dt) nacc[dt] = MFMA16(frag_tr(L + L_KS, QSTR, 32 * ks, 32 * w + 16 * dt, lane), __builtin_bit_cast(bf16x8, wv), nacc[dt]); } } }
        if (w == 0 && c + 1 < nch) mstate = mlstm_scan(gi + ifbi, gf + ifbf, lane, mstate, SC + ((c + 1) & 1) * 384);
        __syncthreads();
        numst = *(const LAS u32x4*)(L + L_NUMB + (tid >> 3) * VSTR + 16 * (tid & 7));
#pragma unroll
        for (int dt = 0; dt < 2; ++dt)
#pragma unroll
            for (int vi = 0; vi < 4; ++vi) *(LAS u32x2*)(L + L_CT + (16 * vi + fr) * QSTR + (32 * w + 16 * dt + 4 * fq) * 2) = pack4(cacc[dt][vi]);
        if (vs == 0 && fr == 0) {
#pragma unroll
            for (int dt = 0; dt < 2; ++dt) *(LAS u32x2*)(NSTB + (32 * w + 16 * dt + 4 * fq) * 2) = pack4(nacc[dt]); }
    }
    ML_STORE(nch - 1);
#undef ML_LOAD
#undef ML_STORE
    float* Cout = F.out + O_PC + (size_t)(b * 4 + h) * 131072;
#pragma unroll
    for (int dt = 0; dt < 2; ++dt)
#pragma unroll
        for (int vi = 0; vi < 4; ++vi)
#pragma unroll
            for (int r = 0; r < 4; ++r) { const int d = 32 * w + 16 * dt + 4 * fq + r, v = 16 * vi + fr; Cout[(size_t)d * 512 + vs * 64 + v] = cacc[dt][vi][r]; }
    if (vs == 0) { if (fr == 0) {
#pragma unroll
            for (int dt = 0; dt < 2; ++dt)
#pragma unroll
                for (int r = 0; r < 4; ++r) F.out[O_PN + (size_t)(b * 4 + h) * 256 + 32 * w + 16 * dt + 4 * fq + r] = nacc[dt][r]; }
        if (tid == 0) F.out[O_PM + b * 4 + h] = mstate; }
}

constexpr int XSTR = 144, BSTR = 272;
constexpr int S_XS = 0, S_XD = 9216, S_XW = 18432, S_BS = 27648, S_CS = 45056, S_HS = 62464, S_GB = 79872, S_SCAL = 89088, S_YB = 98304;

__device__ __forceinline__ void ssd_scan(float dtp, float Ae, int lane, LAS float* sc) {
    const float dt = fmaxf(dtp, 0.f) + fast_log1pexp_neg(fabsf(dtp));
    const float cum = wave_scan_add(dt * Ae);
    const float cl = __shfl(cum, 63);
    sc[lane] = cum; sc[64 + lane] = dt; sc[128 + lane] = fast_exp(cl - cum); sc[192 + lane] = fast_exp(cum);
    if (lane == 0) sc[256] = fast_exp(cl);
}

__device__ __forceinline__ void ssd_prompt_item(Frame& F, const Params& p, const int b, const int e) {
    LAS unsigned char* L = F.lds;
    const int tid = F.tid, lane = F.lane, w = F.wave, fr = lane & 15, fq = lane >> 4;
    const bf16_t* CV = (const bf16_t*)(F.ws + WS_CV); const float* GT = (const float*)(F.ws + WS_GATES);
    bf16_t* YS = (bf16_t*)(F.ws + WS_YS);
    const int g = e >> 3, m0 = b * SEQ; constexpr int nch = SEQ / 64;
    const float dtb = PIN(25)[e], Ae = -expf(PIN(26)[e]), De = PIN(27)[e];
    LAS float* SC = (LAS float*)(L + S_SCAL);
    f32x4 hacc[4];
#pragma unroll
    for (int pi = 0; pi < 4; ++pi) hacc[pi] = (f32x4){0.f, 0.f, 0.f, 0.f};
    u32x4 px, pb[2], pc[2]; float gd = 0.f;
    const bf16_t* xsrc = CV + (size_t)(m0 + (tid >> 3)) * CVP + 2048 + e * 64 + 8 * (tid & 7);
    const bf16_t* bsrc = CV + (size_t)(m0 + (tid >> 4)) * CVP + 4096 + g * 128 + 8 * (tid & 15);
    const float* gsrc = GT + (size_t)(m0 + lane) * 64 + 8 + e;
#define SD_LOAD(c) do { px = *(const u32x4*)(xsrc + (size_t)((c) * 64) * CVP); _Pragma("unroll") for (int i = 0; i < 2; ++i) { pb[i] = *(const u32x4*)(bsrc + (size_t)((c) * 64 + 32 * i) * CVP); pc[i] = *(const u32x4*)(bsrc + (size_t)((c) * 64 + 32 * i) * CVP + 512); } \
        if (w == 0) gd = gsrc[(size_t)((c) * 64) * 64]; } while (0)
    u32x4 yst = {0u, 0u, 0u, 0u};
    bf16_t* ydst = YS + (size_t)(m0 + (tid >> 3)) * 2048 + e * 64 + 8 * (tid & 7);
#define SD_STORE(c) do { *(u32x4*)(ydst + (size_t)((c) * 64) * 2048) = yst; } while (0)
    SD_LOAD(0);
    __syncthreads();
#pragma unroll
    for (int pi = 0; pi < 4; ++pi) *(LAS u32x2*)(L + S_HS + (16 * pi + fr) * BSTR + (16 * w + 4 * fq) * 2) = (u32x2){0u, 0u};
    if (w == 0) ssd_scan(gd + dtb, Ae, lane, SC);
    __syncthreads();
    for (int c = 0; c < nch; ++c) {
        const int t0 = 64 * c; LAS float* sc = SC + (c & 1) * 320;
        { const int row = tid >> 3, c8 = tid & 7; const float dt = sc[64 + row], ed = sc[128 + row]; float x[8]; unpack8(px, x);
          *(LAS u32x4*)(L + S_XS + row * XSTR + 16 * c8) = px; *(LAS u32x4*)(L + S_XD + row * XSTR + 16 * c8) = pack8(x, dt); *(LAS u32x4*)(L + S_XW + row * XSTR + 16 * c8) = pack8(x, dt * ed); }
#pragma unroll
        for (int i = 0; i < 2; ++i) { const int row = (tid >> 4) + 32 * i, c16 = tid & 15; *(LAS u32x4*)(L + S_BS + row * BSTR + 16 * c16) = pb[i]; *(LAS u32x4*)(L + S_CS + row * BSTR + 16 * c16) = pc[i]; }
        __syncthreads();
        if (c > 0) { SD_STORE(c - 1); }
        if (c + 1 < nch) SD_LOAD(c + 1);
        const int ti = w & 3, hf = w >> 2;
        bf16x8 cf[4];
#pragma unroll
        for (int k = 0; k < 4; ++k) cf[k] = frag_row(L + S_CS, BSTR, 16 * ti, 32 * k, lane);
        { f32x4 gacc[2] = {{0.f, 0.f, 0.f, 0.f}, {0.f, 0.f, 0.f, 0.f}};
#pragma unroll
          for (int j = 0; j < 2; ++j) { const int si = 2 * hf + j; if (si <= ti) {
#pragma unroll
                  for (int k = 0; k < 4; ++k) gacc[j] = MFMA16(frag_row(L + S_BS, BSTR, 16 * si, 32 * k, lane), cf[k], gacc[j]); } }
          const int t = 16 * ti + fr; const float cumt = sc[t];
#pragma unroll
          for (int j = 0; j < 2; ++j) { const int si = 2 * hf + j, s0 = 16 * si + 4 * fq; const f32x4 cs = *(const LAS f32x4*)(sc + s0); f32x4 vv;
#pragma unroll
              for (int r = 0; r < 4; ++r) vv[r] = (si <= ti && s0 + r <= t) ? gacc[j][r] * fast_exp(cumt - cs[r]) : 0.f;
              *(LAS u32x2*)(L + S_GB + t * XSTR + s0 * 2) = pack4(vv); } }
        __syncthreads();
        { f32x4 yacc[2] = {{0.f, 0.f, 0.f, 0.f}, {0.f, 0.f, 0.f, 0.f}};
#pragma unroll
          for (int j = 0; j < 2; ++j) { const int pi = 2 * hf + j;
#pragma unroll
              for (int k = 0; k < 4; ++k) yacc[j] = MFMA16(frag_row(L + S_HS, BSTR, 16 * pi, 32 * k, lane), cf[k], yacc[j]); }
          const int t = 16 * ti + fr; const float ec = sc[192 + t]; yacc[0] *= ec; yacc[1] *= ec;
#pragma unroll
          for (int ks = 0; ks < 2; ++ks) if (32 * ks <= 16 * ti + 15) { const bf16x8 gb = frag_row(L + S_GB, XSTR, 16 * ti, 32 * ks, lane);
#pragma unroll
              for (int j = 0; j < 2; ++j) yacc[j] = MFMA16(frag_tr(L + S_XD, XSTR, 32 * ks, 16 * (2 * hf + j), lane), gb, yacc[j]); }
#pragma unroll
          for (int j = 0; j < 2; ++j) { const int p0 = 16 * (2 * hf + j) + 4 * fq; const u32x2 xv = *(const LAS u32x2*)(L + S_XS + t * XSTR + p0 * 2);
              f32x4 y = yacc[j]; y[0] += De * bflo(xv.x); y[1] += De * bfhi(xv.x); y[2] += De * bflo(xv.y); y[3] += De * bfhi(xv.y);
              *(LAS u32x2*)(L + S_YB + t * XSTR + p0 * 2) = pack4(y); } }
        { const float eall = sc[256];
#pragma unroll
          for (int pi = 0; pi < 4; ++pi) hacc[pi] *= eall;
#pragma unroll
          for (int ks = 0; ks < 2; ++ks) { const bf16x8 ba = frag_tr(L + S_BS, BSTR, 32 * ks, 16 * w, lane);
#pragma unroll
              for (int pi = 0; pi < 4; ++pi) hacc[pi] = MFMA16(ba, frag_tr(L + S_XW, XSTR, 32 * ks, 16 * pi, lane), hacc[pi]); } }
        if (w == 0 && c + 1 < nch) ssd_scan(gd + dtb, Ae, lane, SC + ((c + 1) & 1) * 320);
        __syncthreads();
        yst = *(const LAS u32x4*)(L + S_YB + (tid >> 3) * XSTR + 16 * (tid & 7));
#pragma unroll
        for (int pi = 0; pi < 4; ++pi) *(LAS u32x2*)(L + S_HS + (16 * pi + fr) * BSTR + (16 * w + 4 * fq) * 2) = pack4(hacc[pi]);
    }
    SD_STORE(nch - 1);
#undef SD_LOAD
#undef SD_STORE
    float* hout = F.out + O_PSSM + (size_t)(b * 32 + e) * 8192;
#pragma unroll
    for (int pi = 0; pi < 4; ++pi) *(f32x4*)(hout + (size_t)(16 * pi + fr) * 128 + 16 * w + 4 * fq) = hacc[pi];
}

__device__ __forceinline__ void mlstm_sample_item(Frame& F, const Params& p, const int bs, const int h) {
    LAS unsigned char* L = F.lds; const int tid = F.tid, lane = F.lane, w = F.wave;
    const bf16_t* Z = (const bf16_t*)(F.ws + WS_ZIN); const bf16_t* CV = (const bf16_t*)(F.ws + WS_CV); const float* GT = (const float*)(F.ws + WS_GATES);
    bf16_t* NUM = (bf16_t*)(F.ws + WS_NUM); float* DEN = (float*)(F.ws + WS_DEN);
    const int m0 = MP + bs * TS;
    const float* C0 = PIN(4) + (size_t)(bs * 4 + h) * 131072; float* C1 = F.out + O_SC + (size_t)(bs * 4 + h) * 131072;
    LAS float* QKW = (LAS float*)L; LAS float* RED = (LAS float*)(L + 16384); LAS float* NS = (LAS float*)(L + 81920);
    LAS float* SCs = (LAS float*)(L + 82944); LAS float* SW = (LAS float*)(L + 83200); LAS float* QN = (LAS float*)(L + 83456);
    const int v4 = tid & 127, dp = tid >> 7;
    f32x4 vreg[8];
#pragma unroll
    for (int s = 0; s < 8; ++s) { const u32x2 vv = *(const u32x2*)(Z + (size_t)(m0 + s) * ZP + ZV + h * 512 + 4 * v4); vreg[s] = (f32x4){bflo(vv.x), bfhi(vv.x), bflo(vv.y), bfhi(vv.y)}; }
    const u32x4 qk = *(const u32x4*)(CV + (size_t)(m0 + ((tid >> 5) & 7)) * CVP + (tid >> 8) * 1024 + h * 256 + 8 * (tid & 31));
    const float n0v = tid < 256 ? PIN(5)[(size_t)(bs * 4 + h) * 256 + tid] : 0.f;
    __syncthreads();
    { const int isk = tid >> 8, t = (tid >> 5) & 7, c16 = tid & 31; float x[8]; unpack8(qk, x);
#pragma unroll
      for (int e = 0; e < 8; ++e) QKW[(8 * c16 + e) * 16 + isk * 8 + t] = x[e]; }
    if (tid < 256) NS[tid] = n0v;
    if (w == 0) {
        const bool valid = lane < 8; const float mstate = PIN(6)[bs * 4 + h];
        float ipre = 0.f, fpre = 0.f; if (valid) { ipre = GT[(size_t)(m0 + lane) * 64 + h] + PIN(20)[h]; fpre = GT[(size_t)(m0 + lane) * 64 + 4 + h] + PIN(20)[4 + h]; }
        float bsum = valid ? logsigmoidf_(fpre) : 0.f;
#pragma unroll
        for (int o = 1; o < 8; o <<= 1) { const float u = __shfl_up(bsum, o); if (lane >= o) bsum += u; }
        const float a = valid ? ipre - bsum : -INFINITY;
        float cm = a;
#pragma unroll
        for (int o = 1; o < 8; o <<= 1) { const float u = __shfl_up(cm, o); if (lane >= o) cm = fmaxf(cm, u); }
        const float A = fmaxf(mstate, cm); const float Alast = __shfl(A, 7), blast = __shfl(bsum, 7);
        if (valid) { SCs[lane] = a; SCs[8 + lane] = A; SCs[16 + lane] = expf(mstate - A); SCs[24 + lane] = expf(-(bsum + A)); SCs[32 + lane] = expf(a - Alast); }
        if (lane == 0) { SCs[40] = expf(mstate - Alast); F.out[O_SM + bs * 4 + h] = blast + Alast; }
    }
    __syncthreads();
    { const int pr = tid >> 3, part = tid & 7, t = pr >> 3, s = pr & 7; float acc = 0.f;
#pragma unroll 8
      for (int dd = 0; dd < 32; ++dd) { const int d = part * 32 + dd; acc += QKW[d * 16 + t] * QKW[d * 16 + 8 + s]; }
      acc += __shfl_xor(acc, 1); acc += __shfl_xor(acc, 2); acc += __shfl_xor(acc, 4);
      if (part == 0) SW[t * 8 + s] = (s <= t) ? acc * expf(SCs[s] - SCs[8 + t]) : 0.f; }
    if (tid < 64) { const int t = tid >> 3, part = tid & 7; float acc = 0.f;
#pragma unroll 8
      for (int dd = 0; dd < 32; ++dd) { const int d = part * 32 + dd; acc += QKW[d * 16 + t] * NS[d]; }
      acc += __shfl_xor(acc, 1); acc += __shfl_xor(acc, 2); acc += __shfl_xor(acc, 4);
      if (part == 0) QN[t] = acc; }
    if (tid >= 256) { const int d = tid - 256; float s = 0.f;
#pragma unroll
        for (int si = 0; si < 8; ++si) s += SCs[32 + si] * QKW[d * 16 + 8 + si];
        F.out[O_SN + (size_t)(bs * 4 + h) * 256 + d] = SCs[40] * NS[d] + s; }
    __syncthreads();
    if (tid < 8) { const int t = tid; float den = 0.f;
#pragma unroll
        for (int s = 0; s < 8; ++s) den += SW[t * 8 + s];
        den += SCs[16 + t] * QN[t]; DEN[(size_t)(m0 + t) * 4 + h] = fmaxf(fabsf(den), SCs[24 + t]); }
    if (tid >= 256) { const int d = tid - 256;
#pragma unroll
        for (int si = 0; si < 8; ++si) QKW[d * 16 + 8 + si] *= SCs[32 + si]; }
    __syncthreads();
    { const float decay = SCs[40];
      f32x4 acc[8];
#pragma unroll
      for (int t = 0; t < 8; ++t) acc[t] = (f32x4){0.f, 0.f, 0.f, 0.f};
      const float* cin = C0 + (size_t)(dp * 64) * 512 + 4 * v4; float* cout = C1 + (size_t)(dp * 64) * 512 + 4 * v4;
#pragma unroll 1
      for (int d0 = 0; d0 < 64; d0 += 8) {
          f32x4 cc[8];
#pragma unroll
          for (int i = 0; i < 8; ++i) cc[i] = __builtin_nontemporal_load((const f32x4*)(cin + (size_t)(d0 + i) * 512));
#pragma unroll
          for (int i = 0; i < 8; ++i) { const LAS float* qp = QKW + (dp * 64 + d0 + i) * 16;
              const f32x4 q0 = *(const LAS f32x4*)qp, q1 = *(const LAS f32x4*)(qp + 4), k0 = *(const LAS f32x4*)(qp + 8), k1 = *(const LAS f32x4*)(qp + 12);
              f32x4 cn = decay * cc[i];
#pragma unroll
              for (int t = 0; t < 4; ++t) { acc[t] += q0[t] * cc[i]; acc[4 + t] += q1[t] * cc[i]; cn += k0[t] * vreg[t]; cn += k1[t] * vreg[4 + t]; }
              __builtin_nontemporal_store(cn, (f32x4*)(cout + (size_t)(d0 + i) * 512)); }
      }
#pragma unroll
      for (int t = 0; t < 8; ++t) *(LAS f32x4*)(RED + (size_t)(dp * 8 + t) * 512 + 4 * v4) = acc[t]; }
    __syncthreads();
    { const int t = tid >> 6, v8 = tid & 63; float s[8];
#pragma unroll
      for (int e = 0; e < 8; ++e) s[e] = 0.f;
#pragma unroll
      for (int dpp = 0; dpp < 4; ++dpp) { const f32x4 a = *(const LAS f32x4*)(RED + (size_t)(dpp * 8 + t) * 512 + 8 * v8), b = *(const LAS f32x4*)(RED + (size_t)(dpp * 8 + t) * 512 + 8 * v8 + 4);
#pragma unroll
          for (int e = 0; e < 4; ++e) { s[e] += a[e]; s[4 + e] += b[e]; } }
      const float wst = SCs[16 + t];
#pragma unroll
      for (int e = 0; e < 8; ++e) s[e] *= wst;
      for (int si = 0; si <= t; ++si) { const float sw = SW[t * 8 + si]; float x[8]; unpack8(*(const u32x4*)(Z + (size_t)(m0 + si) * ZP + ZV + h * 512 + 8 * v8), x);
#pragma unroll
          for (int e = 0; e < 8; ++e) s[e] += sw * x[e]; }
      *(u32x4*)(NUM + (size_t)(m0 + t) * 2048 + h * 512 + 8 * v8) = pack8(s, 1.0f); }
}

__device__ __forceinline__ void ssd_sample_item(Frame& F, const Params& p, const int bs, const int g) {
    LAS unsigned char* L = F.lds; const int tid = F.tid, lane = F.lane, w = F.wave;
    const bf16_t* CV = (const bf16_t*)(F.ws + WS_CV); const float* GT = (const float*)(F.ws + WS_GATES); bf16_t* YS = (bf16_t*)(F.ws + WS_YS);
    const int m0 = MP + bs * TS;
    LAS float* BSf = (LAS float*)L; LAS float* CSf = (LAS float*)(L + 4096); LAS float* XF = (LAS float*)(L + 8192); LAS float* XWt = (LAS float*)(L + 24576);
    LAS float* XDt = (LAS float*)(L + 40960); LAS float* SC2 = (LAS float*)(L + 57344); LAS float* CB = (LAS float*)(L + 58432); LAS float* YP = (LAS float*)(L + 59392);
    const u32x4 xr = *(const u32x4*)(CV + (size_t)(m0 + (tid >> 6)) * CVP + 2048 + g * 512 + 8 * (tid & 63));
    u32x4 bcr = {0u, 0u, 0u, 0u};
    if (tid < 256) bcr = *(const u32x4*)(CV + (size_t)(m0 + ((tid >> 4) & 7)) * CVP + 4096 + (tid >> 7) * 512 + g * 128 + 8 * (tid & 15));
    __syncthreads();
    { float x[8]; unpack8(xr, x); const int t = tid >> 6, c8 = tid & 63;
#pragma unroll
      for (int e = 0; e < 8; ++e) XF[t * 512 + 8 * c8 + e] = x[e]; }
    if (tid < 256) { float x[8]; unpack8(bcr, x); const int isC = tid >> 7, t = (tid >> 4) & 7, c16 = tid & 15; LAS float* dst = isC ? CSf : BSf;
#pragma unroll
      for (int e = 0; e < 8; ++e) dst[t * 128 + 8 * c16 + e] = x[e]; }
    { const int e = g * 8 + w; const bool valid = lane < 8; const float Ae = -expf(PIN(26)[e]);
      const float dt = valid ? softplusf_(GT[(size_t)(m0 + lane) * 64 + 8 + e] + PIN(25)[e]) : 0.f;
      float cum = dt * Ae;
#pragma unroll
      for (int o = 1; o < 8; o <<= 1) { const float u = __shfl_up(cum, o); if (lane >= o) cum += u; }
      const float cl = __shfl(cum, 7);
      if (valid) { SC2[w * 32 + lane] = cum; SC2[w * 32 + 8 + lane] = dt; SC2[w * 32 + 16 + lane] = expf(cl - cum); SC2[w * 32 + 24 + lane] = expf(cum); }
      if (lane == 0) SC2[256 + w] = expf(cl); }
    __syncthreads();
    { const int pr = tid >> 3, part = tid & 7, t = pr >> 3, s = pr & 7; float acc = 0.f;
#pragma unroll
      for (int nn = 0; nn < 16; ++nn) { const int n = part * 16 + nn; acc += CSf[t * 128 + n] * BSf[s * 128 + n]; }
      acc += __shfl_xor(acc, 1); acc += __shfl_xor(acc, 2); acc += __shfl_xor(acc, 4);
      if (part == 0) CB[t * 8 + s] = acc; }
    { const int el = tid >> 6;
#pragma unroll
      for (int s = 0; s < 8; ++s) { const float x = XF[s * 512 + tid], dt = SC2[el * 32 + 8 + s], ed = SC2[el * 32 + 16 + s]; XDt[tid * 8 + s] = x * dt; XWt[tid * 8 + s] = x * dt * ed; } }
    __syncthreads();
    { const int n8 = tid & 15, prow = tid >> 4;
      float Bn[8][8], Cn[8][8];
#pragma unroll
      for (int s = 0; s < 8; ++s) { const f32x4 b0 = *(const LAS f32x4*)(BSf + s * 128 + 8 * n8), b1 = *(const LAS f32x4*)(BSf + s * 128 + 8 * n8 + 4), c0 = *(const LAS f32x4*)(CSf + s * 128 + 8 * n8), c1 = *(const LAS f32x4*)(CSf + s * 128 + 8 * n8 + 4);
#pragma unroll
          for (int j = 0; j < 4; ++j) { Bn[s][j] = b0[j]; Bn[s][4 + j] = b1[j]; Cn[s][j] = c0[j]; Cn[s][4 + j] = c1[j]; } }
      const float* hin = PIN(8) + (size_t)(bs * 32 + g * 8) * 8192 + 8 * n8; float* hout = F.out + O_SSSM + (size_t)(bs * 32 + g * 8) * 8192 + 8 * n8;
#pragma unroll 1
      for (int it = 0; it < 16; it += 2) {
          f32x4 hv[2][2];
#pragma unroll
          for (int u = 0; u < 2; ++u) { const int row = (it + u) * 32 + prow; hv[u][0] = __builtin_nontemporal_load((const f32x4*)(hin + (size_t)row * 128)); hv[u][1] = __builtin_nontemporal_load((const f32x4*)(hin + (size_t)row * 128 + 4)); }
#pragma unroll
          for (int u = 0; u < 2; ++u) { const int row = (it + u) * 32 + prow; const float eall = SC2[256 + (row >> 6)];
              const f32x4 xw0 = *(const LAS f32x4*)(XWt + row * 8), xw1 = *(const LAS f32x4*)(XWt + row * 8 + 4);
              float hh[8], hn[8], yp[8];
#pragma unroll
              for (int j = 0; j < 4; ++j) { hh[j] = hv[u][0][j]; hh[4 + j] = hv[u][1][j]; }
#pragma unroll
              for (int j = 0; j < 8; ++j) hn[j] = eall * hh[j];
#pragma unroll
              for (int s = 0; s < 8; ++s) { const float xw = s < 4 ? xw0[s & 3] : xw1[s & 3]; float y = 0.f;
#pragma unroll
                  for (int j = 0; j < 8; ++j) { hn[j] += xw * Bn[s][j]; y += Cn[s][j] * hh[j]; }
                  yp[s] = y; }
              f32x4 o0 = {hn[0], hn[1], hn[2], hn[3]}, o1 = {hn[4], hn[5], hn[6], hn[7]};
              __builtin_nontemporal_store(o0, (f32x4*)(hout + (size_t)row * 128)); __builtin_nontemporal_store(o1, (f32x4*)(hout + (size_t)row * 128 + 4));
#pragma unroll
              for (int s = 0; s < 8; ++s) { float y = yp[s]; y += __shfl_xor(y, 1); y += __shfl_xor(y, 2); y += __shfl_xor(y, 4); y += __shfl_xor(y, 8); yp[s] = y; }
              if (n8 == 0) { *(LAS f32x4*)(YP + row * 8) = (f32x4){yp[0], yp[1], yp[2], yp[3]}; *(LAS f32x4*)(YP + row * 8 + 4) = (f32x4){yp[4], yp[5], yp[6], yp[7]}; } }
      } }
    __syncthreads();
    { const int row = tid, el = row >> 6, pp = row & 63, e = g * 8 + el; const float De = PIN(27)[e];
#pragma unroll
      for (int t = 0; t < 8; ++t) { const float cumt = SC2[el * 32 + t]; float y = SC2[el * 32 + 24 + t] * YP[row * 8 + t];
#pragma unroll
          for (int s = 0; s < 8; ++s) if (s <= t) y += CB[t * 8 + s] * expf(cumt - SC2[el * 32 + s]) * XDt[row * 8 + s];
          y += De * XF[t * 512 + row];
          YS[(size_t)(m0 + t) * 2048 + e * 64 + pp] = (bf16_t)(cvt_pk_bf16(y, 0.f) & 0xffffu); } }
}

#ifndef IT_MASK
#define IT_MASK 15
#endif
__device__ __forceinline__ void phase_mixer(Frame& F, const Params& p, const int itm = IT_MASK) {
    if (itm & 1) { for (int it = F.bx; it < 256; it += F.G) { const int x = it & 7, j = it >> 3, pair = x * 4 + (j >> 3); mlstm_prompt_item(F, p, pair >> 2, pair & 3, j & 7); } }
    if (itm & 2) { for (int it = F.bx; it < 256; it += F.G) { const int x = it & 7, j = it >> 3, grp = x * 4 + (j >> 3); ssd_prompt_item(F, p, grp >> 2, (grp & 3) * 8 + (j & 7)); } }
    if (itm & 4) { for (int it = F.bx; it < 4 * (NBS - NS_EARLY); it += F.G) mlstm_sample_item(F, p, NS_EARLY + (it >> 2), it & 3); }
    if (itm & 8) { for (int it = F.bx; it < 4 * (NBS - NS_EARLY); it += F.G) ssd_sample_item(F, p, NS_EARLY + (it >> 2), it & 3); }
}

__device__ __forceinline__ void phase_finish(Frame& F, const Params& p) {
    const bf16_t* Z = (const bf16_t*)(F.ws + WS_ZIN); const bf16_t* NUM = (const bf16_t*)(F.ws + WS_NUM); const bf16_t* YS = (const bf16_t*)(F.ws + WS_YS);
    const float* DEN = (const float*)(F.ws + WS_DEN); bf16_t* HA = (bf16_t*)(F.ws + WS_HA); bf16_t* HB = (bf16_t*)(F.ws + WS_HB);
    const float* hg = PIN(21); const float* sg = PIN(28);
    const int gwv = F.bx * 8 + F.wave, NGW = F.G * 8, lane = F.lane;
    for (int m = gwv; m < MT; m += NGW) {
#pragma unroll
        for (int h = 0; h < 4; ++h) {
            float x[8], o[8], gz[8]; unpack8(*(const u32x4*)(NUM + (size_t)m * 2048 + h * 512 + 8 * lane), x);
            float s = 0.f;
#pragma unroll
            for (int e = 0; e < 8; ++e) s += x[e];
            const float mu = wave_sum(s) * (1.0f / 512.0f); float q = 0.f;
#pragma unroll
            for (int e = 0; e < 8; ++e) { x[e] -= mu; q += x[e] * x[e]; }
            const float var = wave_sum(q) * (1.0f / 512.0f), Dv = DEN[(size_t)m * 4 + h];
            const float rs = 1.0f / sqrtf(var + EPS * Dv * Dv);
            unpack8(*(const u32x4*)(Z + (size_t)m * ZP + ZO + h * 512 + 8 * lane), gz);
            const f32x4 g0 = *(const f32x4*)(hg + h * 512 + 8 * lane), g1 = *(const f32x4*)(hg + h * 512 + 8 * lane + 4);
#pragma unroll
            for (int e = 0; e < 8; ++e) o[e] = x[e] * rs * (e < 4 ? g0[e & 3] : g1[e & 3]) * sigmoidf_(gz[e]);
            if (m < MP) *(u32x2*)((unsigned char*)HA + (size_t)m * 2048 + h * 512 + 8 * lane) = (u32x2){pack4_fp8(o[0], o[1], o[2], o[3], F8_SA), pack4_fp8(o[4], o[5], o[6], o[7], F8_SA)};
            else *(u32x4*)(HA + (size_t)MP * 2048 + fo_index(m - MP, h * 512 + 8 * lane, 2048)) = pack8(o, 1.0f);
        }
#pragma unroll
        for (int gq = 0; gq < 4; ++gq) {
            float y[8], zz[8]; unpack8(*(const u32x4*)(YS + (size_t)m * 2048 + gq * 512 + 8 * lane), y); unpack8(*(const u32x4*)(Z + (size_t)m * ZP + ZZ + gq * 512 + 8 * lane), zz);
            float q = 0.f;
#pragma unroll
            for (int e = 0; e < 8; ++e) { y[e] *= siluf_(zz[e]); q += y[e] * y[e]; }
            const float rs = 1.0f / sqrtf(wave_sum(q) * (1.0f / 512.0f) + EPS);
            const f32x4 g0 = *(const f32x4*)(sg + gq * 512 + 8 * lane), g1 = *(const f32x4*)(sg + gq * 512 + 8 * lane + 4);
#pragma unroll
            for (int e = 0; e < 8; ++e) y[e] = y[e] * rs * (e < 4 ? g0[e & 3] : g1[e & 3]);
            if (m < MP) *(u32x2*)((unsigned char*)HB + (size_t)m * 2048 + gq * 512 + 8 * lane) = (u32x2){pack4_fp8(y[0], y[1], y[2], y[3], F8_SA), pack4_fp8(y[4], y[5], y[6], y[7], F8_SA)};
            else *(u32x4*)(HB + (size_t)MP * 2048 + fo_index(m - MP, gq * 512 + 8 * lane, 2048)) = pack8(y, 1.0f);
        }
    }
    const int gt = F.bx * NTHREADS + F.tid, NGT = F.G * NTHREADS;
    constexpr int N1 = NBP * 3 * 2048, N2 = NBS * 3 * 2048, N3 = NBP * 3 * 3072, N4 = NBS * 3 * 3072;
    for (int i = gt; i < N1 + N2 + N3 + N4; i += NGT) {
        int j = i;
        if (j < N1) { const int b = j / 6144, r = (j / 2048) % 3, ch = j % 2048; F.out[O_PMC + j] = bf2f(Z[(size_t)(b * SEQ + SEQ - 3 + r) * ZP + ch]); continue; } j -= N1;
        if (j < N2) { const int b = j / 6144, r = (j / 2048) % 3, ch = j % 2048; F.out[O_SMC + j] = bf2f(Z[(size_t)(MP + b * TS + TS - 3 + r) * ZP + ch]); continue; } j -= N2;
        if (j < N3) { const int b = j / 9216, r = (j / 3072) % 3, ch = j % 3072; F.out[O_PSC + j] = bf2f(Z[(size_t)(b * SEQ + SEQ - 3 + r) * ZP + ZX + ch]); continue; } j -= N3;
        { const int b = j / 9216, r = (j / 3072) % 3, ch = j % 3072; F.out[O_SSC + j] = bf2f(Z[(size_t)(MP + b * TS + TS - 3 + r) * ZP + ZX + ch]); }
    }
}


#ifndef STAG_LEVELS
#define STAG_LEVELS 8
#endif
#ifndef STAG_SLEEP
#define STAG_SLEEP 16
#endif
__device__ __forceinline__ void stagger_start(const Frame& F) { const int sl = (F.bx >> 3) & (STAG_LEVELS - 1); for (int q = 0; q < sl; ++q) __builtin_amdgcn_s_sleep(STAG_SLEEP); }

constexpr int LDS_BYTES = 147456;
constexpr int NPHASE = 15;

__global__ void __launch_bounds__(NTHREADS, 2) fwd_kernel(Params p) {
    extern __shared__ __attribute__((aligned(16))) unsigned char lds_raw[];
    Frame F;
    F.lds = (LAS unsigned char*)lds_raw;
    F.tid = threadIdx.x; F.lane = F.tid & 63; F.wave = __builtin_amdgcn_readfirstlane(F.tid >> 6);
    F.G = gridDim.x; F.bx = blockIdx.x;
    F.out = p.out; F.ws = p.ws;
    unsigned char* ws = p.ws;
    bf16_t* U = (bf16_t*)(ws + WS_U); bf16_t* H = (bf16_t*)(ws + WS_H); float* X1 = (float*)(ws + WS_X1);
    bf16_t* ZIN = (bf16_t*)(ws + WS_ZIN); float* GATES = (float*)(ws + WS_GATES); float* MOD = (float*)(ws + WS_MOD);
    const int lo = p.ph_lo, hi = p.ph_hi;
#ifndef PH_MASK
#define PH_MASK 0xfffff
#endif
#define IN(k) (((PH_MASK >> (k)) & 1) && lo <= (k) && (k) < hi)
#ifndef DUP_MASK
#define DUP_MASK 0
#endif
#define DUP(k) ((DUP_MASK >> (k)) & 1)
    volatile LAS unsigned* MISC = (volatile LAS unsigned*)(F.lds + LDS_BYTES - 64);
    if (F.tid < 16) MISC[F.tid] = 0u;
    if (F.tid == 0) { volatile LAS unsigned* T = (volatile LAS unsigned*)(F.lds + PTAB_OFF);
#pragma unroll
        for (int k = 0; k < 36; ++k) { const uint64_t a = (uint64_t)p.in[k]; T[2 * k] = (unsigned)a; T[2 * k + 1] = (unsigned)(a >> 32); } }
    __syncthreads();
    XcdBarrier bar; bar.bar = (unsigned*)(ws + WS_CTL); bar.x = 0; bar.st = nullptr;
    if (hi - lo > 1) bar = xcd_barrier_post((unsigned*)(ws + WS_CTL), MISC);
#define SEAM(k) do { if (IN(k) && IN((k) + 1)) { xcd_barrier(bar); } } while (0)

    if (IN(0)) { phase_silu_c(F, p); phase_prep<0>(F, p); if (hi - lo > 1) xcd_barrier(bar); phase_adaln(F, p); } SEAM(0);
    if (IN(1)) { phase_norm_mod(F, PIN(0), PIN(1), PIN(12), 0 * DM, 1 * DM, U); if (DUP(1)) phase_norm_mod(F, PIN(0), PIN(1), PIN(12), 0 * DM, 1 * DM, U); } SEAM(1);
    if (IN(2)) { pg8::Gemm g{U, U, (const bf16_t*)(ws + WS_WUP1), (const bf16_t*)(ws + WS_WUP1), DM / 2}; pg8::Order S;
        if (F.bx < 192) { stagger_start(F); S.init_from(MT, 2 * DFF, 192, F.bx, 0, 1496); } else { phase_prep<1>(F, p); S.init_from(MT, 2 * DFF, 64, F.bx - 192, 1496, 1496); }
        pg8::EpiSwiGLU E{H, F8_INV}; pg8::gemm_phase<pg8::EpiSwiGLU, true, pg8::Order, true>(F.lds, g, S, E); } SEAM(2);
    float* XS = (float*)(ws + WS_XS); unsigned* CNT = (unsigned*)(ws + WS_CTL) + CW_CNT; bf16_t* U2 = (bf16_t*)(ws + WS_U2);
    if (IN(3)) { stagger_start(F); pg8::Gemm g{H, H, (const bf16_t*)(ws + WS_WDN1), (const bf16_t*)(ws + WS_WDN1), DFF / 2}; pg8::Order S; S.init(MP, DM, F.G, F.bx, 0);
        pg8::EpiResidNorm<false> E{PIN(0), X1, MOD + 2 * DM, PIN(16), MOD + 3 * DM, MOD + 4 * DM, U, nullptr, XS, CNT, 0.5f * F8_INV, 0}; pg8::gemm_phase<pg8::EpiResidNorm<false>, true, pg8::Order, true>(F.lds, g, S, E);
        small_phase_resid_norm<DFF, false>(F, H, (const bf16_t*)(ws + WS_FDN1), PIN(1), X1, MOD + 2 * DM, 0.5f, PIN(16), MOD + 3 * DM, MOD + 4 * DM, U, nullptr, XS, CNT); } SEAM(3);
    if (IN(5)) {
        const pg8::Gemm g{U, U, (const bf16_t*)(ws + WS_WIN), (const bf16_t*)(ws + WS_WIN), DM}; const pg8::EpiZin E{ZIN, GATES};
        { stagger_start(F); const pg8::OrderSample S{F.bx}; pg8::gemm_phase<pg8::EpiZin, true, pg8::OrderSample>(F.lds, g, S, E); }
        if (F.bx >= 208 && F.bx < 224) small_gates_tile(F, U, (const bf16_t*)(ws + WS_FG), GATES, MP / 64 + (F.bx - 208));
        if (F.bx >= 224) { for (int k = 0; k < 4; ++k) small_gates_tile(F, U, (const bf16_t*)(ws + WS_FG), GATES, 4 * (F.bx - 224) + k); }
        xcd_barrier(bar);
        if (F.bx >= 192) {
            const int s0 = F.bx - 192;
            for (int k = F.wave; k < 10; k += 8) conv_item(F, p, 5120 + 10 * s0 + k);
            asm volatile("s_waitcnt vmcnt(0)" ::: "memory"); __syncthreads(); __builtin_amdgcn_fence(__ATOMIC_ACQUIRE, "agent");
#pragma unroll 1
            for (int k = 0; k < 4; ++k) mlstm_sample_item(F, p, s0, k);
#pragma unroll 1
            for (int k = 0; k < 4; ++k) ssd_sample_item(F, p, s0, k);
            for (int k = 0; k < 2; ++k) small_gates_tile(F, U, (const bf16_t*)(ws + WS_FG), GATES, 128 + 2 * s0 + k);
        } else stagger_start(F);
        __syncthreads();
        { const pg8::OrderPrompt S{F.bx}; pg8::gemm_phase<pg8::EpiZin, true, pg8::OrderPrompt>(F.lds, g, S, E); }
        } SEAM(5);
    if (IN(6)) { phase_conv(F, p); if (DUP(6)) phase_conv(F, p); } SEAM(6);
    #ifndef DUP_IT
#define DUP_IT 15
#endif
    if (IN(7)) { phase_mixer(F, p, p.itm); } SEAM(7);
    if (IN(8)) { phase_finish(F, p); if (DUP(8)) phase_finish(F, p); } SEAM(8);
    if (IN(9)) { stagger_start(F); pg8::Gemm g{(const bf16_t*)(ws + WS_HA), (const bf16_t*)(ws + WS_HB), (const bf16_t*)(ws + WS_WPA), (const bf16_t*)(ws + WS_WPB), 2048 / 2}; pg8::Order S; S.init(MP, DM, F.G, F.bx, 1);
        pg8::EpiMerge E{ZIN, (float*)(ws + WS_TMP), U, F8_INV}; pg8::gemm_phase<pg8::EpiMerge, true, pg8::Order, true>(F.lds, g, S, E);
        small_phase_merge(F, (const bf16_t*)(ws + WS_HA), (const bf16_t*)(ws + WS_HB), (const bf16_t*)(ws + WS_FPA), (const bf16_t*)(ws + WS_FPB), ZIN, U); } SEAM(9);
    if (IN(10)) { stagger_start(F); pg8::Gemm g{U, U, (const bf16_t*)(ws + WS_WOUT), (const bf16_t*)(ws + WS_WOUT), DM / 2}; pg8::Order S; S.init(MP, DM, F.G, F.bx, 0);
        pg8::EpiResidNorm<false> E{X1, X1, MOD + 5 * DM, PIN(31), MOD + 6 * DM, MOD + 7 * DM, U2, nullptr, XS + (size_t)MT * 16, CNT + CNT_STRIDE, 1.0f * F8_INV, 1}; pg8::gemm_phase<pg8::EpiResidNorm<false>, true, pg8::Order, true>(F.lds, g, S, E);
        small_phase_resid_norm<DM, false>(F, U, (const bf16_t*)(ws + WS_FOUT), X1 + (size_t)MP * DM, X1, MOD + 5 * DM, 1.0f, PIN(31), MOD + 6 * DM, MOD + 7 * DM, U2, nullptr, XS + (size_t)MT * 16, CNT + CNT_STRIDE); } SEAM(10);
    if (IN(12)) { stagger_start(F); pg8::Gemm g{U2, U2, (const bf16_t*)(ws + WS_WUP2), (const bf16_t*)(ws + WS_WUP2), DM / 2}; pg8::Order S; S.init(MT, 2 * DFF, F.G, F.bx, 0);
        pg8::EpiSwiGLU E{H, F8_INV}; pg8::gemm_phase<pg8::EpiSwiGLU, true, pg8::Order, true>(F.lds, g, S, E); } SEAM(12);
    if (IN(13)) { stagger_start(F); pg8::Gemm g{H, H, (const bf16_t*)(ws + WS_WDN2), (const bf16_t*)(ws + WS_WDN2), DFF / 2}; pg8::Order S; S.init(MP, DM, F.G, F.bx, 0);
        pg8::EpiResidNorm<true> E{X1, nullptr, MOD + 8 * DM, PIN(35), nullptr, nullptr, nullptr, p.out, XS + (size_t)2 * MT * 16, CNT + 2 * CNT_STRIDE, 0.5f * F8_INV, 0}; pg8::gemm_phase<pg8::EpiResidNorm<true>, true, pg8::Order, true>(F.lds, g, S, E);
        small_phase_resid_norm<DFF, true>(F, H, (const bf16_t*)(ws + WS_FDN2), X1 + (size_t)MP * DM, nullptr, MOD + 8 * DM, 0.5f, PIN(35), nullptr, nullptr, nullptr, p.out, XS + (size_t)2 * MT * 16, CNT + 2 * CNT_STRIDE); }
#undef IN
#undef SEAM
}

extern "C" void kernel_launch(void* const* d_in, const int* in_sizes, int n_in, void* d_out, int out_size, void* d_ws, size_t ws_size, hipStream_t stream) {
    static int grid = 0;
    if (grid == 0) {
        if (n_in != 36 || ws_size < WS_END) { fprintf(stderr, "kernel_launch: expected 36 inputs and >= %zu bytes of workspace (got %d, %zu)\n", (size_t)WS_END, n_in, ws_size); grid = -1; return; }
        int dev = 0, cus = 0, per_cu = 0;
        hipGetDevice(&dev); hipDeviceGetAttribute(&cus, hipDeviceAttributeMultiprocessorCount, dev);
        hipFuncSetAttribute((const void*)fwd_kernel, hipFuncAttributeMaxDynamicSharedMemorySize, LDS_BYTES);
        hipOccupancyMaxActiveBlocksPerMultiprocessor(&per_cu, (const void*)fwd_kernel, NTHREADS, LDS_BYTES);
        if (per_cu < 1) { fprintf(stderr, "kernel_launch: occupancy query says %d blocks per CU\n", per_cu); grid = -1; return; }
        grid = cus;
        if (grid != 256) { fprintf(stderr, "kernel_launch: the fused-norm GEMM epilogues need exactly 256 workgroups (one 256x256 tile each); this device has %d CUs\n", cus); grid = -1; return; }
    }
    if (grid < 0) return;
    Params p{};
    for (int i = 0; i < 36; ++i) p.in[i] = (const float*)d_in[i];
    p.out = (float*)d_out; p.ws = (unsigned char*)d_ws; p.itm = 15;
#if MK_LAUNCH_PER_PHASE
    for (int ph = 0; ph < NPHASE; ++ph) { p.ph_lo = ph; p.ph_hi = ph + 1; hipLaunchKernelGGL(fwd_kernel, dim3(grid), dim3(NTHREADS), LDS_BYTES, stream, p); }
#else
    p.ph_lo = 0; p.ph_hi = NPHASE;
    if (hipMemsetAsync((char*)d_ws + WS_CTL, 0, 98304, stream) != hipSuccess) { fprintf(stderr, "kernel_launch: memset of the barrier words failed\n"); return; }
    void* args[] = {&p};
    hipError_t e = hipLaunchCooperativeKernel((const void*)fwd_kernel, dim3(grid), dim3(NTHREADS), args, LDS_BYTES, stream);
    if (e != hipSuccess) fprintf(stderr, "cooperative launch failed: %s (grid %d)\n", hipGetErrorString(e), grid);
#ifdef PROBE_PH
    for (int r = 0; r < PROBE_REPS; ++r) { Params q = p; q.ph_lo = PROBE_PH; q.ph_hi = PROBE_PH + 1; q.itm = PROBE_ITM; hipLaunchKernelGGL(fwd_kernel, dim3(grid), dim3(NTHREADS), LDS_BYTES, stream, q); }
#endif
#endif
}
```

Baseline: 1.655 ms.

## Move decode-batch small GEMMs to FP8 MFMA and store residual stream in bf16

The sample-path (decode) small GEMMs in the merge and residual-norm phases switch from bf16 MFMA on the fo_index layout to FP8 scaled MFMA (16x16x128) with a new fo8_index fragment layout. Producers of H, HA, HB, U and the transposed weights now write FP8 in this layout, and the coefficients gain the FP8 dequant factor. Separately, the intermediate residual X1 is stored as bf16 instead of fp32 and readers unpack it. This halves memory traffic on these paths and doubles MFMA throughput, at the cost of lower precision in the decode activations and the residual stream.

```diff
diff --git a/kernel.hip b/kernel.hip
--- a/kernel.hip
+++ b/kernel.hip
@@ -80,6 +80,7 @@
 __device__ __forceinline__ u32x2 pack4(const f32x4 v) { u32x2 w; w.x = cvt_pk_bf16(v[0], v[1]); w.y = cvt_pk_bf16(v[2], v[3]); return w; }
 __device__ __forceinline__ void unpack8(const u32x4 v, float (&x)[8]) { x[0] = bflo(v.x); x[1] = bfhi(v.x); x[2] = bflo(v.y); x[3] = bfhi(v.y); x[4] = bflo(v.z); x[5] = bfhi(v.z); x[6] = bflo(v.w); x[7] = bfhi(v.w); }
 __device__ __forceinline__ size_t fo_index(int r, int k, int K) { return ((size_t)((r >> 4) * (K >> 5) + (k >> 5))) * 512 + (size_t)((((r & 15) + 16 * ((k >> 3) & 3)) << 3) + (k & 7)); }
+__device__ __forceinline__ size_t fo8_index(int r, int k, int K) { return ((size_t)((r >> 4) * (K >> 7) + (k >> 7))) * 2048 + (size_t)((((r & 15) + 16 * ((k >> 5) & 3)) << 5) + (k & 31)); }
 __device__ __forceinline__ float wave_scan_add(float v) {
     v += __builtin_bit_cast(float, __builtin_amdgcn_update_dpp(0, __builtin_bit_cast(int, v), 0x111, 0xf, 0xf, true));
     v += __builtin_bit_cast(float, __builtin_amdgcn_update_dpp(0, __builtin_bit_cast(int, v), 0x112, 0xf, 0xf, true));
@@ -247,7 +248,7 @@
                 w.z = cvt_pk_bf16(siluf_(a1[0]) * b1[0], siluf_(a1[1]) * b1[1]); w.w = cvt_pk_bf16(siluf_(a1[2]) * b1[2], siluf_(a1[3]) * b1[3]);
                 const int row = row0 + ai * HALF + m * 16;
                 if (u.pm < MP / BM) *(u32x2*)((unsigned char*)H + (size_t)row * DFF + hc0) = (u32x2){pack4_fp8(siluf_(a0[0]) * b0[0], siluf_(a0[1]) * b0[1], siluf_(a0[2]) * b0[2], siluf_(a0[3]) * b0[3], F8_SA), pack4_fp8(siluf_(a1[0]) * b1[0], siluf_(a1[1]) * b1[1], siluf_(a1[2]) * b1[2], siluf_(a1[3]) * b1[3], F8_SA)};
-                else *(u32x4*)(H + (size_t)MP * DFF + fo_index(row - MP, hc0, DFF)) = w; }
+                else *(u32x2*)((unsigned char*)H + (size_t)MP * DFF * 2 + fo8_index(row - MP, hc0, DFF)) = (u32x2){pack4_fp8(siluf_(a0[0]) * b0[0], siluf_(a0[1]) * b0[1], siluf_(a0[2]) * b0[2], siluf_(a0[3]) * b0[3], F8_SA), pack4_fp8(siluf_(a1[0]) * b1[0], siluf_(a1[1]) * b1[1], siluf_(a1[2]) * b1[2], siluf_(a1[3]) * b1[3], F8_SA)}; }
     }
 };
 struct EpiResid {
@@ -291,11 +292,14 @@
 #pragma unroll
           for (int ai = 0; ai < 2; ++ai)
 #pragma unroll
-              for (int m = 0; m < 4; ++m) { const int rt = rowt + ai * HALF + m * 16; const float* xr = xin_ + (size_t)(u.pm * BM + rt) * DM + col0; float ss = 0.f;
-#pragma unroll
-                  for (int bj = 0; bj < 2; ++bj)
-#pragma unroll
-                      for (int n = 0; n < 2; ++n) { const f32x4 x = *(const f32x4*)(xr + bj * HALF + n * 4) + gv[bj][n] * acc[ai][bj][m][n]; acc[ai][bj][m][n] = x; ss += (x[0] * x[0] + x[1] * x[1]) + (x[2] * x[2] + x[3] * x[3]); }
+              for (int m = 0; m < 4; ++m) { const int rt = rowt + ai * HALF + m * 16; const size_t xo = (size_t)(u.pm * BM + rt) * DM + col0; float ss = 0.f;
+#pragma unroll
+                  for (int bj = 0; bj < 2; ++bj) { f32x4 xv[2];
+                      if (FINAL || pad_) { const u32x4 t = *(const u32x4*)((const bf16_t*)xin_ + xo + bj * HALF);
+                          xv[0] = (f32x4){bflo(t.x), bfhi(t.x), bflo(t.y), bfhi(t.y)}; xv[1] = (f32x4){bflo(t.z), bfhi(t.z), bflo(t.w), bfhi(t.w)}; }
+                      else { xv[0] = *(const f32x4*)(xin_ + xo + bj * HALF); xv[1] = *(const f32x4*)(xin_ + xo + bj * HALF + 4); }
+#pragma unroll
+                      for (int n = 0; n < 2; ++n) { const f32x4 x = xv[n] + gv[bj][n] * acc[ai][bj][m][n]; acc[ai][bj][m][n] = x; ss += (x[0] * x[0] + x[1] * x[1]) + (x[2] * x[2] + x[3] * x[3]); } }
                   ss += __shfl_xor(ss, 16); ss += __shfl_xor(ss, 32);
                   if (fq == 0) P[rt * 4 + wc] = ss;
                   asm volatile("" ::: "memory"); } }
@@ -325,7 +329,7 @@
 #pragma unroll
                 for (int bj = 0; bj < 2; ++bj) { const f32x4 x0 = acc[ai][bj][m][0], x1 = acc[ai][bj][m][1]; const int o = bj * HALF;
                     if constexpr (FINAL) { *(f32x4*)(Yout_ + off + o) = x0 * r * fac[bj][0]; *(f32x4*)(Yout_ + off + o + 4) = x1 * r * fac[bj][1]; }
-                    else { *(f32x4*)(Xout_ + off + o) = x0; *(f32x4*)(Xout_ + off + o + 4) = x1;
+                    else { { const u32x2 r0 = pack4(x0), r1 = pack4(x1); *(u32x4*)((bf16_t*)Xout_ + off + o) = (u32x4){r0.x, r0.y, r1.x, r1.y}; }
                         const f32x4 y0 = x0 * r * fac[bj][0] + shv[bj][0], y1 = x1 * r * fac[bj][1] + shv[bj][1];
                         if (pad_) *(u32x2*)((unsigned char*)Uout_ + off + o) = (u32x2){pack4_fp8(y0[0], y0[1], y0[2], y0[3], F8_SA), pack4_fp8(y1[0], y1[1], y1[2], y1[3], F8_SA)};
                         else { const u32x2 w0 = pack4(y0), w1 = pack4(y1); *(u32x4*)(Uout_ + off + o) = (u32x4){w0.x, w0.y, w1.x, w1.y}; } } } }
@@ -418,6 +422,29 @@
 #pragma unroll
         for (int tm = 0; tm < 4; ++tm) PART[(wave * 16 + tn * 4 + tm) * 64 + lane] = acc[tn][tm];
 }
+template <int KTOT>
+__device__ __forceinline__ void small_gemm_partials8(LAS unsigned char* lds, const unsigned char* A8, const unsigned char* B8, int wave, int lane) {
+    constexpr int NST = KTOT / 128; const int s0 = (wave * NST) >> 3, s1 = ((wave + 1) * NST) >> 3; const int one = 0x7F7F7F7F;
+    f32x4 acc[4][4];
+#pragma unroll
+    for (int i = 0; i < 4; ++i)
+#pragma unroll
+        for (int j = 0; j < 4; ++j) acc[i][j] = (f32x4){0.f, 0.f, 0.f, 0.f};
+#pragma unroll 1
+    for (int t = s0; t < s1; ++t) { v8i_t a[4], b[4];
+#pragma unroll
+        for (int i = 0; i < 4; ++i) { a[i] = *(const v8i_t*)(A8 + ((size_t)(i * NST + t)) * 2048 + 32 * lane); b[i] = *(const v8i_t*)(B8 + ((size_t)(i * NST + t)) * 2048 + 32 * lane); }
+#pragma unroll
+        for (int tn = 0; tn < 4; ++tn)
+#pragma unroll
+            for (int tm = 0; tm < 4; ++tm) asm volatile("v_mfma_scale_f32_16x16x128_f8f6f4 %0, %1, %2, %0, %3, %3 op_sel_hi:[0,0,0]" : "+v"(acc[tn][tm]) : "v"(b[tn]), "v"(a[tm]), "v"(one)); }
+    asm volatile("s_nop 15\n\ts_nop 15" ::: "memory");
+    LAS f32x4* PART = (LAS f32x4*)lds;
+#pragma unroll
+    for (int tn = 0; tn < 4; ++tn)
+#pragma unroll
+        for (int tm = 0; tm < 4; ++tm) PART[(wave * 16 + tn * 4 + tm) * 64 + lane] = acc[tn][tm];
+}
 __device__ __forceinline__ f32x4 small_gemm_sum(LAS unsigned char* lds, int tid, int j) {
     const LAS f32x4* PART = (const LAS f32x4*)lds; const int tile = 8 * j + (tid >> 6), ln = tid & 63; f32x4 sum = PART[tile * 64 + ln];
 #pragma unroll
@@ -442,13 +469,15 @@
     LAS float* P2 = (LAS float*)(F.lds + 131072); LAS float* S2 = (LAS float*)(F.lds + 131072 + 512);
     for (int st = F.bx; st < 256; st += F.G) { const int x = st & 7, j0 = st >> 3, sm = 4 * (x >> 1) + (j0 >> 3), sn = 8 * (x & 1) + (j0 & 7);
         __syncthreads();
-        small_gemm_partials<KTOT, true, true>(F.lds, A + (size_t)(MP + 64 * sm) * KTOT, Bt + (size_t)(64 * sn) * KTOT, F.wave, F.lane);
+        small_gemm_partials8<KTOT>(F.lds, (const unsigned char*)A + (size_t)MP * KTOT * 2 + (size_t)(64 * sm) * KTOT, (const unsigned char*)Bt + (size_t)(64 * sn) * KTOT, F.wave, F.lane);
         __syncthreads();
         const int fr = F.lane & 15, fq = F.lane >> 4, tm = F.wave & 3, rl = 16 * tm + fr, ms = 64 * sm + rl, row = MP + ms, bid = NBP + (ms >> 3);
         f32x4 xn[2]; float ss = 0.f;
 #pragma unroll
         for (int j = 0; j < 2; ++j) { const int n = 64 * sn + 16 * (2 * j + (F.wave >> 2)) + 4 * fq;
-            const f32x4 x4 = *(const f32x4*)(xin_s + (size_t)ms * DM + n) + coef * *(const f32x4*)(gmod + (size_t)bid * NMOD + n) * small_gemm_sum(F.lds, F.tid, j);
+            f32x4 xi; if constexpr (KTOT == DFF && !FINAL) xi = *(const f32x4*)(xin_s + (size_t)ms * DM + n);
+            else { const u32x2 t = *(const u32x2*)((const bf16_t*)xin_s + (size_t)ms * DM + n); xi = (f32x4){bflo(t.x), bfhi(t.x), bflo(t.y), bfhi(t.y)}; }
+            const f32x4 x4 = xi + coef * *(const f32x4*)(gmod + (size_t)bid * NMOD + n) * small_gemm_sum(F.lds, F.tid, j);
             xn[j] = x4; ss += (x4[0] * x4[0] + x4[1] * x4[1]) + (x4[2] * x4[2] + x4[3] * x4[3]); }
         ss += __shfl_xor(ss, 16); ss += __shfl_xor(ss, 32);
         if (fq == 0) P2[(F.wave >> 2) * 64 + rl] = ss;
@@ -467,7 +496,7 @@
 #pragma unroll
         for (int j = 0; j < 2; ++j) { const int n = 64 * sn + 16 * (2 * j + (F.wave >> 2)) + 4 * fq; const f32x4 g4 = *(const f32x4*)(gw + n);
             if constexpr (FINAL) *(f32x4*)(Yout + (size_t)row * DM + n) = xn[j] * r * g4;
-            else { *(f32x4*)(Xout + (size_t)row * DM + n) = xn[j];
+            else { *(u32x2*)((bf16_t*)Xout + (size_t)row * DM + n) = pack4(xn[j]);
                 const f32x4 yq = xn[j] * r * g4 * (1.0f + *(const f32x4*)(scmod + (size_t)bid * NMOD + n)) + *(const f32x4*)(shmod + (size_t)bid * NMOD + n);
                 if constexpr (KTOT == DM) *(unsigned*)((unsigned char*)Uout + (size_t)row * DM + n) = pack4_fp8(yq[0], yq[1], yq[2], yq[3], F8_SA);
                 else *(u32x2*)(Uout + (size_t)row * DM + n) = pack4(yq); } } }
@@ -484,20 +513,20 @@
 __device__ __forceinline__ void small_phase_merge(Frame& F, const bf16_t* HA, const bf16_t* HB, const bf16_t* WA, const bf16_t* WB, const bf16_t* Z, bf16_t* U) {
     for (int st = F.bx; st < 256; st += F.G) { const int x = st & 7, j = st >> 3, sm = 4 * (x >> 1) + (j >> 3), sn = 8 * (x & 1) + (j & 7); f32x4 va[2], vb[2];
         __syncthreads();
-        small_gemm_partials<2048, true, true>(F.lds, HA + (size_t)(MP + 64 * sm) * 2048, WA + (size_t)(64 * sn) * 2048, F.wave, F.lane);
-        __syncthreads();
-        va[0] = small_gemm_sum(F.lds, F.tid, 0); va[1] = small_gemm_sum(F.lds, F.tid, 1);
-        __syncthreads();
-        small_gemm_partials<2048, true, true>(F.lds, HB + (size_t)(MP + 64 * sm) * 2048, WB + (size_t)(64 * sn) * 2048, F.wave, F.lane);
-        __syncthreads();
-        vb[0] = small_gemm_sum(F.lds, F.tid, 0); vb[1] = small_gemm_sum(F.lds, F.tid, 1);
+        small_gemm_partials8<2048>(F.lds, (const unsigned char*)HA + (size_t)MP * 2048 * 2 + (size_t)(64 * sm) * 2048, (const unsigned char*)WA + (size_t)(64 * sn) * 2048, F.wave, F.lane);
+        __syncthreads();
+        va[0] = small_gemm_sum(F.lds, F.tid, 0) * F8_INV; va[1] = small_gemm_sum(F.lds, F.tid, 1) * F8_INV;
+        __syncthreads();
+        small_gemm_partials8<2048>(F.lds, (const unsigned char*)HB + (size_t)MP * 2048 * 2 + (size_t)(64 * sm) * 2048, (const unsigned char*)WB + (size_t)(64 * sn) * 2048, F.wave, F.lane);
+        __syncthreads();
+        vb[0] = small_gemm_sum(F.lds, F.tid, 0) * F8_INV; vb[1] = small_gemm_sum(F.lds, F.tid, 1) * F8_INV;
 #pragma unroll
         for (int j = 0; j < 2; ++j) { const int tile = 8 * j + (F.tid >> 6), tn = tile >> 2, tm = tile & 3;
             const int row = MP + 64 * sm + 16 * tm + (F.lane & 15), n = 64 * sn + 16 * tn + 4 * (F.lane >> 4);
             const u32x2 ga = *(const u32x2*)(Z + (size_t)row * ZP + ZGA + n), gb = *(const u32x2*)(Z + (size_t)row * ZP + ZGB + n);
             f32x4 o; o[0] = sigmoidf_(bflo(ga.x)) * va[j][0] + sigmoidf_(bflo(gb.x)) * vb[j][0]; o[1] = sigmoidf_(bfhi(ga.x)) * va[j][1] + sigmoidf_(bfhi(gb.x)) * vb[j][1];
             o[2] = sigmoidf_(bflo(ga.y)) * va[j][2] + sigmoidf_(bflo(gb.y)) * vb[j][2]; o[3] = sigmoidf_(bfhi(ga.y)) * va[j][3] + sigmoidf_(bfhi(gb.y)) * vb[j][3];
-            *(u32x2*)(U + (size_t)MP * DM + fo_index(row - MP, n, DM)) = pack4(o); } }
+            *(unsigned*)((unsigned char*)U + (size_t)MP * DM * 2 + fo8_index(row - MP, n, DM)) = pack4_fp8(o[0], o[1], o[2], o[3], F8_SA); } }
 }
 
 #define GAS __attribute__((address_space(1)))
@@ -576,8 +605,10 @@
     const int c = lane & 7;
 #pragma unroll
     for (int j = 0; j < 4; ++j) { const int n = (lane >> 3) + 8 * j; const LAS float* s = scr + (8 * c) * 33 + n;
-        if constexpr (SrcFn::F8) *(u32x2*)((unsigned char*)WT + (size_t)(n0 + n) * K + k0 + 8 * c) = (u32x2){pack4_fp8(s[0 * 33], s[1 * 33], s[2 * 33], s[3 * 33], F8_SW), pack4_fp8(s[4 * 33], s[5 * 33], s[6 * 33], s[7 * 33], F8_SW)};
-        if constexpr (SrcFn::F8) { if (WF == nullptr) continue; }
+        if constexpr (SrcFn::F8) { const u32x2 f8 = (u32x2){pack4_fp8(s[0 * 33], s[1 * 33], s[2 * 33], s[3 * 33], F8_SW), pack4_fp8(s[4 * 33], s[5 * 33], s[6 * 33], s[7 * 33], F8_SW)};
+            *(u32x2*)((unsigned char*)WT + (size_t)(n0 + n) * K + k0 + 8 * c) = f8;
+            if (WF != nullptr) *(u32x2*)((unsigned char*)WF + fo8_index(n0 + n, k0 + 8 * c, K)) = f8;
+            continue; }
         u32x4 o; o.x = cvt_pk_bf16(s[0 * 33], s[1 * 33]); o.y = cvt_pk_bf16(s[2 * 33], s[3 * 33]); o.z = cvt_pk_bf16(s[4 * 33], s[5 * 33]); o.w = cvt_pk_bf16(s[6 * 33], s[7 * 33]);
         if constexpr (!SrcFn::F8) *(u32x4*)(WT + (size_t)(n0 + n) * K + k0 + 8 * c) = o;
         if (WF != nullptr && n0 >= fo_row0) *(u32x4*)(WF + fo_index(n0 + n - fo_row0, k0 + 8 * c, K)) = o; }
@@ -1203,7 +1234,7 @@
 #pragma unroll
             for (int e = 0; e < 8; ++e) o[e] = x[e] * rs * (e < 4 ? g0[e & 3] : g1[e & 3]) * sigmoidf_(gz[e]);
             if (m < MP) *(u32x2*)((unsigned char*)HA + (size_t)m * 2048 + h * 512 + 8 * lane) = (u32x2){pack4_fp8(o[0], o[1], o[2], o[3], F8_SA), pack4_fp8(o[4], o[5], o[6], o[7], F8_SA)};
-            else *(u32x4*)(HA + (size_t)MP * 2048 + fo_index(m - MP, h * 512 + 8 * lane, 2048)) = pack8(o, 1.0f);
+            else *(u32x2*)((unsigned char*)HA + (size_t)MP * 2048 * 2 + fo8_index(m - MP, h * 512 + 8 * lane, 2048)) = (u32x2){pack4_fp8(o[0], o[1], o[2], o[3], F8_SA), pack4_fp8(o[4], o[5], o[6], o[7], F8_SA)};
         }
 #pragma unroll
         for (int gq = 0; gq < 4; ++gq) {
@@ -1216,7 +1247,7 @@
 #pragma unroll
             for (int e = 0; e < 8; ++e) y[e] = y[e] * rs * (e < 4 ? g0[e & 3] : g1[e & 3]);
             if (m < MP) *(u32x2*)((unsigned char*)HB + (size_t)m * 2048 + gq * 512 + 8 * lane) = (u32x2){pack4_fp8(y[0], y[1], y[2], y[3], F8_SA), pack4_fp8(y[4], y[5], y[6], y[7], F8_SA)};
-            else *(u32x4*)(HB + (size_t)MP * 2048 + fo_index(m - MP, gq * 512 + 8 * lane, 2048)) = pack8(y, 1.0f);
+            else *(u32x2*)((unsigned char*)HB + (size_t)MP * 2048 * 2 + fo8_index(m - MP, gq * 512 + 8 * lane, 2048)) = (u32x2){pack4_fp8(y[0], y[1], y[2], y[3], F8_SA), pack4_fp8(y[4], y[5], y[6], y[7], F8_SA)};
         }
     }
     const int gt = F.bx * NTHREADS + F.tid, NGT = F.G * NTHREADS;
@@ -1279,7 +1310,7 @@
     float* XS = (float*)(ws + WS_XS); unsigned* CNT = (unsigned*)(ws + WS_CTL) + CW_CNT; bf16_t* U2 = (bf16_t*)(ws + WS_U2);
     if (IN(3)) { stagger_start(F); pg8::Gemm g{H, H, (const bf16_t*)(ws + WS_WDN1), (const bf16_t*)(ws + WS_WDN1), DFF / 2}; pg8::Order S; S.init(MP, DM, F.G, F.bx, 0);
         pg8::EpiResidNorm<false> E{PIN(0), X1, MOD + 2 * DM, PIN(16), MOD + 3 * DM, MOD + 4 * DM, U, nullptr, XS, CNT, 0.5f * F8_INV, 0}; pg8::gemm_phase<pg8::EpiResidNorm<false>, true, pg8::Order, true>(F.lds, g, S, E);
-        small_phase_resid_norm<DFF, false>(F, H, (const bf16_t*)(ws + WS_FDN1), PIN(1), X1, MOD + 2 * DM, 0.5f, PIN(16), MOD + 3 * DM, MOD + 4 * DM, U, nullptr, XS, CNT); } SEAM(3);
+        small_phase_resid_norm<DFF, false>(F, H, (const bf16_t*)(ws + WS_FDN1), PIN(1), X1, MOD + 2 * DM, 0.5f * F8_INV, PIN(16), MOD + 3 * DM, MOD + 4 * DM, U, nullptr, XS, CNT); } SEAM(3);
     if (IN(5)) {
         const pg8::Gemm g{U, U, (const bf16_t*)(ws + WS_WIN), (const bf16_t*)(ws + WS_WIN), DM}; const pg8::EpiZin E{ZIN, GATES};
         { stagger_start(F); const pg8::OrderSample S{F.bx}; pg8::gemm_phase<pg8::EpiZin, true, pg8::OrderSample>(F.lds, g, S, E); }
@@ -1310,12 +1341,12 @@
         small_phase_merge(F, (const bf16_t*)(ws + WS_HA), (const bf16_t*)(ws + WS_HB), (const bf16_t*)(ws + WS_FPA), (const bf16_t*)(ws + WS_FPB), ZIN, U); } SEAM(9);
     if (IN(10)) { stagger_start(F); pg8::Gemm g{U, U, (const bf16_t*)(ws + WS_WOUT), (const bf16_t*)(ws + WS_WOUT), DM / 2}; pg8::Order S; S.init(MP, DM, F.G, F.bx, 0);
         pg8::EpiResidNorm<false> E{X1, X1, MOD + 5 * DM, PIN(31), MOD + 6 * DM, MOD + 7 * DM, U2, nullptr, XS + (size_t)MT * 16, CNT + CNT_STRIDE, 1.0f * F8_INV, 1}; pg8::gemm_phase<pg8::EpiResidNorm<false>, true, pg8::Order, true>(F.lds, g, S, E);
-        small_phase_resid_norm<DM, false>(F, U, (const bf16_t*)(ws + WS_FOUT), X1 + (size_t)MP * DM, X1, MOD + 5 * DM, 1.0f, PIN(31), MOD + 6 * DM, MOD + 7 * DM, U2, nullptr, XS + (size_t)MT * 16, CNT + CNT_STRIDE); } SEAM(10);
+        small_phase_resid_norm<DM, false>(F, U, (const bf16_t*)(ws + WS_FOUT), (const float*)((const bf16_t*)X1 + (size_t)MP * DM), X1, MOD + 5 * DM, 1.0f * F8_INV, PIN(31), MOD + 6 * DM, MOD + 7 * DM, U2, nullptr, XS + (size_t)MT * 16, CNT + CNT_STRIDE); } SEAM(10);
     if (IN(12)) { stagger_start(F); pg8::Gemm g{U2, U2, (const bf16_t*)(ws + WS_WUP2), (const bf16_t*)(ws + WS_WUP2), DM / 2}; pg8::Order S; S.init(MT, 2 * DFF, F.G, F.bx, 0);
         pg8::EpiSwiGLU E{H, F8_INV}; pg8::gemm_phase<pg8::EpiSwiGLU, true, pg8::Order, true>(F.lds, g, S, E); } SEAM(12);
     if (IN(13)) { stagger_start(F); pg8::Gemm g{H, H, (const bf16_t*)(ws + WS_WDN2), (const bf16_t*)(ws + WS_WDN2), DFF / 2}; pg8::Order S; S.init(MP, DM, F.G, F.bx, 0);
         pg8::EpiResidNorm<true> E{X1, nullptr, MOD + 8 * DM, PIN(35), nullptr, nullptr, nullptr, p.out, XS + (size_t)2 * MT * 16, CNT + 2 * CNT_STRIDE, 0.5f * F8_INV, 0}; pg8::gemm_phase<pg8::EpiResidNorm<true>, true, pg8::Order, true>(F.lds, g, S, E);
-        small_phase_resid_norm<DFF, true>(F, H, (const bf16_t*)(ws + WS_FDN2), X1 + (size_t)MP * DM, nullptr, MOD + 8 * DM, 0.5f, PIN(35), nullptr, nullptr, nullptr, p.out, XS + (size_t)2 * MT * 16, CNT + 2 * CNT_STRIDE); }
+        small_phase_resid_norm<DFF, true>(F, H, (const bf16_t*)(ws + WS_FDN2), (const float*)((const bf16_t*)X1 + (size_t)MP * DM), nullptr, MOD + 8 * DM, 0.5f * F8_INV, PIN(35), nullptr, nullptr, nullptr, p.out, XS + (size_t)2 * MT * 16, CNT + 2 * CNT_STRIDE); }
 #undef IN
 #undef SEAM
 }
```

After: 1.613 ms, median of 2. 2.6% less time.
